# Optimization experiments

Measured on AMD Instinct MI355X. Metric: run time of the kernel, lower is better.

The kernel has to match this reference:

```python
"""Two-layer hybrid decoder trunk with parallel gated token mixers.

Each layer: x += W_o( sum_b sigmoid(gate_b(h)) * P_b(mixer_b(h)) ), h = RMSNorm(x), then x += SwiGLU(RMSNorm(x)).
Mixers (all causal, all fed by ONE combined input projection of h):
  A: RWKV-7 time mixing (data-dependent decay, generalised delta-rule matrix state)
  B: multi-scale causal pooling (windows 2/4/8/16, mean minus self, per-group linear, per-channel scale)
  C: short gated convolution  B * conv3(C * u)
  D: sliding-window (128) grouped-query attention with per-head sinks, QK-norm and rotary
Inputs:  x (BATCH, SEQ, D_MODEL) float32, positions (BATCH, SEQ) int32, stacked per-layer weights.
Output:  (BATCH, SEQ, D_MODEL).
"""
import jax, jax.numpy as jnp
from jax import lax

D_MODEL = 1024
BATCH = 16
SEQ = 4096
DEPTH = 2

RW_HEADS = 8
RW_HEAD_DIM = 64
RW_W = RW_HEADS * RW_HEAD_DIM
DECAY_LORA = 64
ICLR_LORA = 64
GATE_LORA = 128
LNX_EPS = 64e-5
RW_COLS = 3 * RW_W + DECAY_LORA + ICLR_LORA + GATE_LORA
POOL_GROUPS = 4
POOL_W = 512
POOL_GW = POOL_W // POOL_GROUPS
POOL_WINDOWS = (2, 4, 8, 16)
POOL_MAXW = 16
CONV_W = 512
CONV_K = 3
ATT_HQ = 8
ATT_HKV = 2
ATT_G = ATT_HQ // ATT_HKV
ATT_HD = 64
ATT_WINDOW = 128
ATT_BLOCK = 128
ROPE_THETA = 10000.0
ATT_COLS = (ATT_HQ + 2 * ATT_HKV) * ATT_HD
N_BRANCH = 4
GATE_COLS = N_BRANCH * D_MODEL
IN_COLS = RW_COLS + POOL_W + 3 * CONV_W + ATT_COLS + GATE_COLS
IN_SPLITS = (RW_COLS, RW_COLS + POOL_W, RW_COLS + POOL_W + 3 * CONV_W, RW_COLS + POOL_W + 3 * CONV_W + ATT_COLS)
D_FF = ((8 * D_MODEL // 3 + 255) // 256) * 256
NORM_EPS = 1e-6


def rms_norm(x, g):
    xf = x.astype(jnp.float32)
    y = xf * lax.rsqrt(jnp.mean(xf * xf, axis=-1, keepdims=True) + NORM_EPS)
    return (y * g.astype(jnp.float32)).astype(x.dtype)


def token_shift(u):
    return jnp.pad(u, ((0, 0), (1, 0), (0, 0)))[:, :-1]


def wkv7_scan(r, decay, k, v, kk, a):
    b, s, h, n = r.shape

    def step(state, inp):
        r_t, w_t, k_t, v_t, kk_t, a_t = inp
        s_kk = jnp.einsum('bhij,bhj->bhi', state, kk_t)
        state = (state * w_t[:, :, None, :]
                 - s_kk[..., None] * (kk_t * a_t)[:, :, None, :]
                 + v_t[..., None] * k_t[:, :, None, :])
        y_t = jnp.einsum('bhij,bhj->bhi', state, r_t)
        return state, y_t

    xs = tuple(jnp.moveaxis(t, 1, 0) for t in (r, decay, k, v, kk, a))
    state0 = jnp.zeros((b, h, n, n), jnp.float32)
    _, ys = lax.scan(step, state0, xs)
    return jnp.moveaxis(ys, 0, 1)


def rwkv7_mixer(p, mu, w_decay_up, w0, a_up, a0, g_up, k_k, k_a, r_k, lnx_g, lnx_b):
    dt = p.dtype
    b, s, _ = p.shape
    p = p.astype(jnp.float32)
    p = p + (token_shift(p) - p) * mu.astype(jnp.float32)
    r, k, v, wd, ad, gd = jnp.split(
        p, [RW_W, 2 * RW_W, 3 * RW_W, 3 * RW_W + DECAY_LORA, 3 * RW_W + DECAY_LORA + ICLR_LORA], axis=-1)
    w = -jax.nn.softplus(-(w0 + jnp.tanh(wd) @ w_decay_up)) - 0.5
    decay = jnp.exp(-jnp.exp(w))
    a = jax.nn.sigmoid(a0 + ad @ a_up)
    g = jax.nn.sigmoid(gd) @ g_up
    heads = lambda t: t.reshape(b, s, RW_HEADS, RW_HEAD_DIM)
    kk = heads(k * k_k)
    kk = kk / jnp.maximum(jnp.sqrt(jnp.sum(kk * kk, axis=-1, keepdims=True)), 1e-12)
    k = k * (1.0 + (a - 1.0) * k_a)
    rh, kh, vh, ah = heads(r), heads(k), heads(v), heads(a)
    y = wkv7_scan(rh, heads(decay), kh, vh, kk, ah)
    mean = jnp.mean(y, axis=-1, keepdims=True)
    var = jnp.mean(jnp.square(y - mean), axis=-1, keepdims=True)
    y = ((y - mean) * lax.rsqrt(var + LNX_EPS)).reshape(b, s, RW_W) * lnx_g + lnx_b
    bonus = jnp.sum(rh * kh * r_k.astype(jnp.float32), axis=-1, keepdims=True) * vh
    y = y + bonus.reshape(b, s, RW_W)
    return (y * g).astype(dt)


def pool_mixer(u, pool_w, pool_scale):
    dt = u.dtype
    b, s, _ = u.shape
    uf = u.astype(jnp.float32)
    cs = jnp.cumsum(uf, axis=1)
    cs_pad = jnp.pad(cs, ((0, 0), (POOL_MAXW, 0), (0, 0)))
    t = jnp.arange(s)
    outs = []
    for gi, win in enumerate(POOL_WINDOWS):
        sl = slice(gi * POOL_GW, (gi + 1) * POOL_GW)
        lag = cs_pad[:, POOL_MAXW - win:POOL_MAXW - win + s, sl]
        count = jnp.minimum(t + 1, win).astype(jnp.float32)[None, :, None]
        outs.append((cs[..., sl] - lag) / count - uf[..., sl])
    z = jnp.stack(outs, axis=2)
    z = jnp.einsum('bsgc,gcd->bsgd', z, pool_w.astype(jnp.float32)).reshape(b, s, POOL_W)
    return (z * pool_scale.astype(jnp.float32)).astype(dt)


def causal_depthwise_conv(u, w):
    c = u.shape[-1]
    return lax.conv_general_dilated(
        u, w[:, None, :].astype(u.dtype), window_strides=(1,), padding=[(CONV_K - 1, 0)],
        dimension_numbers=('NWC', 'WIO', 'NWC'), feature_group_count=c)


def short_conv_mixer(p, conv_w):
    b_gate, c_gate, u = jnp.split(p, [CONV_W, 2 * CONV_W], axis=-1)
    return b_gate * causal_depthwise_conv(c_gate * u, conv_w)


def rope(x, positions):
    half = x.shape[-1] // 2
    inv = ROPE_THETA ** (-jnp.arange(half, dtype=jnp.float32) * 2.0 / x.shape[-1])
    ang = positions.astype(jnp.float32)[..., None] * inv
    cos, sin = jnp.cos(ang)[:, :, None, :], jnp.sin(ang)[:, :, None, :]
    x1, x2 = x[..., :half], x[..., half:]
    return jnp.concatenate([x1 * cos - x2 * sin, x2 * cos + x1 * sin], axis=-1)


def swa_sink_attention(p, positions, q_norm_g, k_norm_g, sinks):
    dt = p.dtype
    b, s, _ = p.shape
    q, k, v = jnp.split(p, [ATT_HQ * ATT_HD, (ATT_HQ + ATT_HKV) * ATT_HD], axis=-1)
    q = rope(rms_norm(q.reshape(b, s, ATT_HQ, ATT_HD), q_norm_g).astype(jnp.float32), positions)
    k = rope(rms_norm(k.reshape(b, s, ATT_HKV, ATT_HD), k_norm_g).astype(jnp.float32), positions)
    v = v.reshape(b, s, ATT_HKV, ATT_HD).astype(jnp.float32)
    nb = s // ATT_BLOCK
    qb = q.reshape(b, nb, ATT_BLOCK, ATT_HKV, ATT_G, ATT_HD)

    def with_prev(t):
        t = t.reshape(b, nb, ATT_BLOCK, ATT_HKV, ATT_HD)
        prev = jnp.pad(t, ((0, 0), (1, 0), (0, 0), (0, 0), (0, 0)))[:, :-1]
        return jnp.concatenate([prev, t], axis=2)

    kc, vc = with_prev(k), with_prev(v)
    scores = jnp.einsum('bnqkgd,bnjkd->bnkgqj', qb, kc) * (ATT_HD ** -0.5)
    qi = jnp.arange(ATT_BLOCK)[:, None] + ATT_BLOCK
    kj = jnp.arange(2 * ATT_BLOCK)[None, :]
    dist = qi - kj
    band = (dist >= 0) & (dist < ATT_WINDOW)
    has_prev = (jnp.arange(nb)[:, None, None] > 0) | (kj >= ATT_BLOCK)[None]
    mask = band[None] & has_prev
    scores = jnp.where(mask[None, :, None, None], scores, -jnp.inf)
    sink = sinks.astype(jnp.float32).reshape(ATT_HKV, ATT_G)[None, None, :, :, None, None]
    m = jnp.maximum(jnp.max(scores, axis=-1, keepdims=True), sink)
    e = jnp.exp(scores - m)
    probs = e / (jnp.sum(e, axis=-1, keepdims=True) + jnp.exp(sink - m))
    o = jnp.einsum('bnkgqj,bnjkd->bnqkgd', probs, vc).reshape(b, s, ATT_HQ * ATT_HD)
    return o.astype(dt)


def setup_inputs(seed: int = 0) -> dict:
    key = jax.random.key(seed)
    ks = jax.random.split(key, 32)
    f32 = jnp.float32
    nrm = lambda i, shape, scale: jax.random.normal(ks[i], shape, f32) * scale
    L = DEPTH
    x = jax.random.normal(ks[0], (BATCH, SEQ, D_MODEL), f32)
    offset = jax.random.randint(ks[1], (BATCH, 1), 0, 1024, dtype=jnp.int32)
    positions = offset + jnp.arange(SEQ, dtype=jnp.int32)[None, :]
    return {
        'x': x,
        'positions': positions,
        'norm1_g': 1.0 + nrm(2, (L, D_MODEL), 0.02),
        'w_in': nrm(3, (L, D_MODEL, IN_COLS), D_MODEL ** -0.5),
        'shift_mu': jax.random.uniform(ks[4], (L, RW_COLS), f32),
        'w_decay_up': nrm(5, (L, DECAY_LORA, RW_W), 0.1 * DECAY_LORA ** -0.5),
        'w0': jax.random.uniform(ks[6], (L, RW_W), f32, -5.0, -0.5),
        'a_up': nrm(7, (L, ICLR_LORA, RW_W), ICLR_LORA ** -0.5),
        'a0': nrm(8, (L, RW_W), 0.1),
        'g_up': nrm(9, (L, GATE_LORA, RW_W), GATE_LORA ** -0.5),
        'k_k': 0.85 + nrm(10, (L, RW_W), 0.05),
        'k_a': 1.0 + nrm(11, (L, RW_W), 0.05),
        'r_k': nrm(12, (L, RW_HEADS, RW_HEAD_DIM), 0.1),
        'lnx_g': 1.0 + nrm(13, (L, RW_W), 0.02),
        'lnx_b': nrm(14, (L, RW_W), 0.02),
        'w_rwkv_out': nrm(15, (L, RW_W, D_MODEL), RW_W ** -0.5),
        'pool_w': nrm(16, (L, POOL_GROUPS, POOL_GW, POOL_GW), POOL_GW ** -0.5),
        'pool_scale': 1.0 + nrm(17, (L, POOL_W), 0.1),
        'w_pool_out': nrm(18, (L, POOL_W, D_MODEL), POOL_W ** -0.5),
        'conv_w': nrm(19, (L, CONV_K, CONV_W), CONV_K ** -0.5),
        'w_conv_out': nrm(20, (L, CONV_W, D_MODEL), CONV_W ** -0.5),
        'q_norm_g': 1.0 + nrm(21, (L, ATT_HD), 0.02),
        'k_norm_g': 1.0 + nrm(22, (L, ATT_HD), 0.02),
        'sinks': nrm(23, (L, ATT_HQ), 1.0),
        'w_attn_out': nrm(24, (L, ATT_HQ * ATT_HD, D_MODEL), (ATT_HQ * ATT_HD) ** -0.5),
        'w_o': nrm(25, (L, D_MODEL, D_MODEL), D_MODEL ** -0.5),
        'norm2_g': 1.0 + nrm(26, (L, D_MODEL), 0.02),
        'w_ffn_gate': nrm(27, (L, D_MODEL, D_FF), D_MODEL ** -0.5),
        'w_ffn_up': nrm(28, (L, D_MODEL, D_FF), D_MODEL ** -0.5),
        'w_ffn_down': nrm(29, (L, D_FF, D_MODEL), D_FF ** -0.5),
    }


def reference(x, positions, norm1_g, w_in, shift_mu, w_decay_up, w0, a_up, a0, g_up, k_k, k_a, r_k,
              lnx_g, lnx_b, w_rwkv_out, pool_w, pool_scale, w_pool_out, conv_w, w_conv_out,
              q_norm_g, k_norm_g, sinks, w_attn_out, w_o, norm2_g, w_ffn_gate, w_ffn_up, w_ffn_down):
    b, s, d = x.shape
    for i in range(DEPTH):
        h = rms_norm(x, norm1_g[i])
        p = h @ w_in[i]
        p_rw, p_pool, p_conv, p_att, p_gate = jnp.split(p, IN_SPLITS, axis=-1)
        y_a = rwkv7_mixer(p_rw, shift_mu[i], w_decay_up[i], w0[i], a_up[i], a0[i], g_up[i],
                          k_k[i], k_a[i], r_k[i], lnx_g[i], lnx_b[i]) @ w_rwkv_out[i]
        y_b = pool_mixer(p_pool, pool_w[i], pool_scale[i]) @ w_pool_out[i]
        y_c = short_conv_mixer(p_conv, conv_w[i]) @ w_conv_out[i]
        y_d = swa_sink_attention(p_att, positions, q_norm_g[i], k_norm_g[i], sinks[i]) @ w_attn_out[i]
        gates = jax.nn.sigmoid(p_gate.astype(jnp.float32)).reshape(b, s, N_BRANCH, d).astype(x.dtype)
        mixed = (gates[:, :, 0] * y_a + gates[:, :, 1] * y_b
                 + gates[:, :, 2] * y_c + gates[:, :, 3] * y_d)
        x = x + mixed @ w_o[i]
        h = rms_norm(x, norm2_g[i])
        x = x + (jax.nn.silu(h @ w_ffn_gate[i]) * (h @ w_ffn_up[i])) @ w_ffn_down[i]
    return x
```

## Files before the change

### kernel.hip

```cpp
#include <hip/hip_runtime.h>
#include <hip/hip_cooperative_groups.h>
#include <cstdio>
#include <cstdint>
namespace cg = cooperative_groups;

#define LAS __attribute__((address_space(3)))
typedef unsigned short bf16_t;
typedef short bf16x8 __attribute__((ext_vector_type(8)));
typedef float f32x4 __attribute__((ext_vector_type(4)));
typedef float f32x2 __attribute__((ext_vector_type(2)));
typedef unsigned u32x4 __attribute__((ext_vector_type(4)));
typedef unsigned u32x2 __attribute__((ext_vector_type(2)));

constexpr int MTOK = 65536, SEQ = 4096, DM = 1024, NL = 2;
constexpr int RWC = 1792, INC = 8704, DFF = 2816;
constexpr int NTHR = 512;
constexpr size_t MiB = 1u << 20;
constexpr size_t OW_IN = 0, OW_LORA = 8912896, OW_BR = OW_LORA + 393216, OW_O = OW_BR + 2097152, OW_GU = OW_O + 1048576, OW_D = OW_GU + 5767168, LW_ELEMS = OW_D + 2883584;
constexpr size_t WS_W = 0, WS_BONUS = 82 * MiB, WS_ROPE = 84 * MiB, WS_H = 92 * MiB, WS_M3 = 220 * MiB, WS_PRW = 412 * MiB, WS_PPOOL = 636 * MiB,
                 WS_PCONV = 700 * MiB, WS_PATT = 892 * MiB, WS_ALORA = 988 * MiB, WS_END = 1020 * MiB;
constexpr size_t WS_CTL = 81 * MiB;
constexpr size_t WS_LORA = 636 * MiB, WS_YRAW = 828 * MiB, WS_MA = 892 * MiB, WS_GSCR = 956 * MiB, WS_MIXED = 412 * MiB, WS_ACT = 220 * MiB;
static_assert(2 * LW_ELEMS * 2 <= 81 * MiB, "weights fit below the control words");
constexpr int LDS_BYTES = 147456;

struct Params { const void* in[30]; float* out; unsigned char* ws; int ph_lo, ph_hi; };

__device__ __forceinline__ unsigned cvt_pk_bf16(float lo, float hi) { unsigned r; asm volatile("v_cvt_pk_bf16_f32 %0, %1, %2" : "=v"(r) : "v"(lo), "v"(hi)); return r; }
__device__ __forceinline__ void unpack8(const u32x4 w, float (&f)[8]) {
    f[0] = __uint_as_float(w.x << 16); f[1] = __uint_as_float(w.x & 0xffff0000u); f[2] = __uint_as_float(w.y << 16); f[3] = __uint_as_float(w.y & 0xffff0000u);
    f[4] = __uint_as_float(w.z << 16); f[5] = __uint_as_float(w.z & 0xffff0000u); f[6] = __uint_as_float(w.w << 16); f[7] = __uint_as_float(w.w & 0xffff0000u);
}
__device__ __forceinline__ u32x4 pack8(const float (&f)[8]) { u32x4 w; w.x = cvt_pk_bf16(f[0], f[1]); w.y = cvt_pk_bf16(f[2], f[3]); w.z = cvt_pk_bf16(f[4], f[5]); w.w = cvt_pk_bf16(f[6], f[7]); return w; }
__device__ __forceinline__ u32x4 ld16(const bf16_t* p) { return *(const u32x4*)p; }
__device__ __forceinline__ void ld8f(const float* p, float (&f)[8]) { const f32x4 a = *(const f32x4*)p, b = *(const f32x4*)(p + 4); f[0] = a.x; f[1] = a.y; f[2] = a.z; f[3] = a.w; f[4] = b.x; f[5] = b.y; f[6] = b.z; f[7] = b.w; }
__device__ __forceinline__ float sigmoidf_(float x) { return 1.0f / (1.0f + __expf(-x)); }
__device__ __forceinline__ const void* karg(int idx) {
    const __attribute__((address_space(4))) unsigned long long* kp = (const __attribute__((address_space(4))) unsigned long long*)__builtin_amdgcn_kernarg_segment_ptr();
    asm volatile("" : "+s"(kp));
    return (const void*)kp[idx];
}
#define KWS ((unsigned char*)karg(31))
#define KOUT ((float*)karg(30))
__device__ __forceinline__ int tid_(int wv) { int t; asm volatile("v_mbcnt_lo_u32_b32 %0, -1, 0\n\tv_mbcnt_hi_u32_b32 %0, -1, %0" : "=v"(t)); return (wv << 6) | t; }
__device__ __forceinline__ int bid_() { int b = blockIdx.x; asm volatile("" : "+s"(b)); return b; }
__device__ __forceinline__ float dpp_sum8(float v) {
    v += __builtin_bit_cast(float, __builtin_amdgcn_mov_dpp(__builtin_bit_cast(int, v), 0xB1, 0xF, 0xF, true));
    v += __builtin_bit_cast(float, __builtin_amdgcn_mov_dpp(__builtin_bit_cast(int, v), 0x4E, 0xF, 0xF, true));
    v += __builtin_bit_cast(float, __builtin_amdgcn_mov_dpp(__builtin_bit_cast(int, v), 0x141, 0xF, 0xF, true));
    return v;
}

namespace pg {
constexpr int BM = 256, BK = 64, HALF = 128, HTB = HALF * BK * 2, NXCD = 8, WGM = 8;
__device__ __forceinline__ int lds_byte(int r, int c) { const int st = (r >> 4) * 2 + (c >> 5), rr = r & 15, cc = c & 31, ob = rr * 64 + cc * 2; return st * 1024 + (ob ^ (((ob >> 9) & 1) << 5)); }
__device__ __forceinline__ void stage_rc(int b, int& R, int& C) { const int st = b / 1024, sb = b % 1024, swz = sb ^ (((sb >> 9) & 1) << 5); R = (st >> 1) * 16 + swz / 64; C = (st & 1) * 32 + (swz % 64) / 2; }
__device__ __forceinline__ int perm32(int rho) { const int n = rho >> 4, i = rho & 15; return 8 * (i >> 2) + 4 * n + (i & 3); }

struct GUnit { const char* A; const char* B; unsigned lda2, ldb2; int nt, pm, pn, aux; };

__device__ __forceinline__ bool tile_order(int i, int G, int c, int nM, int nN, int& pm, int& pn) {
    const int nwg = nM * nN; const long L = (long)i * G + c; if (L >= nwg) return false;
    int wgid = (int)L; { const int q = nwg / NXCD, r = nwg % NXCD, xcd = wgid % NXCD, off = wgid / NXCD; wgid = (xcd < r ? xcd * (q + 1) : r * (q + 1) + (xcd - r) * q) + off; }
    const int nig = WGM * nN, gid = wgid / nig, fm = gid * WGM, gsz = (nM - fm) < WGM ? (nM - fm) : WGM;
    pm = fm + ((wgid % nig) % gsz); pn = (wgid % nig) / gsz; return true;
}
struct DenseSched {
    const char* A; const char* B; unsigned lda2, ldb2; int nt, nM, nN, G, c;
    __device__ __forceinline__ bool next(int i, GUnit& u) const {
        int pm, pn; if (!tile_order(i, G, c, nM, nN, pm, pn)) return false;
        u.A = A + (size_t)pm * 256 * lda2; u.B = B + (size_t)pn * 256 * ldb2; u.lda2 = lda2; u.ldb2 = ldb2; u.nt = nt; u.pm = pm; u.pn = pn; u.aux = 0; return true;
    }
};
struct BRSched {
    const char* H; const char* WIN; const char* MA; const char* M3; const char* WBR; int G, c;
    __device__ __forceinline__ bool next(int i, GUnit& u) const {
        int pm, pn; if (!tile_order(i >> 3, G, c, 256, 4, pm, pn)) return false;
        const int sub = i & 7, b = sub >> 1;
        if ((sub & 1) == 0) { u.A = H + (size_t)pm * 256 * 2048; u.lda2 = 2048; u.B = WIN + (size_t)(4608 + b * 1024 + pn * 256) * 2048; u.ldb2 = 2048; u.nt = 16; }
        else { if (b == 0) { u.A = MA + (size_t)pm * 256 * 1024; u.lda2 = 1024; } else { u.A = M3 + (size_t)(b - 1) * 1024 + (size_t)pm * 256 * 3072; u.lda2 = 3072; }
               u.B = WBR + (size_t)b * (1024 * 512 * 2) + (size_t)pn * 256 * 1024; u.ldb2 = 1024; u.nt = 8; }
        u.pm = pm; u.pn = pn; u.aux = sub; return true;
    }
};

template <class Epi, class Sched>
__device__ __forceinline__ void gemm_phase(LAS unsigned char* lds, const Sched& S, const Epi& E, const int wv) {
    const int tid = tid_(wv), wid = __builtin_amdgcn_readfirstlane(tid >> 6), lane = tid & 63, wr = wid >> 2, wc = wid & 3, fr = lane & 15, fq = lane >> 4;
    const size_t kstep = (size_t)(BK * 2);
    const unsigned ldsw = (unsigned)wid * 1024u;
    const int aoff = lds_byte(wr * 64 + fr, fq * 8), boff = lds_byte(wc * 32 + fr, fq * 8);
#define PG_SA(b, h) (((b) * 2 + (h)) * HTB)
#define PG_SB(b, h) ((4 + (b) * 2 + (h)) * HTB)
#define PG_STAGE(bufoff, gbase, voff, ld2) do { \
        __builtin_amdgcn_global_load_lds((const unsigned*)((const char*)(gbase) + (voff)), (LAS unsigned*)(lds + (bufoff) + ldsw), 16, 0, 0); \
        __builtin_amdgcn_global_load_lds((const unsigned*)((const char*)(gbase) + (size_t)64 * (ld2) + (voff)), (LAS unsigned*)(lds + (bufoff) + ldsw + 8192), 16, 0, 0); } while (0)
#define PG_LDA(dst, b, h) do { _Pragma("unroll") for (int m = 0; m < 4; ++m) _Pragma("unroll") for (int k = 0; k < 2; ++k) dst[m][k] = *(const LAS bf16x8*)(lds + PG_SA(b, h) + aoff + m * 2048 + k * 1024); } while (0)
#define PG_LDB(dst, b, h) do { _Pragma("unroll") for (int n = 0; n < 2; ++n) _Pragma("unroll") for (int k = 0; k < 2; ++k) dst[n][k] = *(const LAS bf16x8*)(lds + PG_SB(b, h) + boff + n * 2048 + k * 1024); } while (0)
#define PG_MMA(ai, bj, At, Bt) do { __builtin_amdgcn_s_setprio(1); _Pragma("unroll") for (int m = 0; m < 4; ++m) _Pragma("unroll") for (int n = 0; n < 2; ++n) _Pragma("unroll") for (int k = 0; k < 2; ++k) \
        acc[ai][bj][m][n] = __builtin_amdgcn_mfma_f32_16x16x32_bf16(Bt[n][k], At[m][k], acc[ai][bj][m][n], 0, 0, 0); __builtin_amdgcn_s_setprio(0); } while (0)
#define PG_WAIT_V(n) asm volatile("s_waitcnt vmcnt(" #n ")" ::: "memory")
#define PG_WAIT_L(n) asm volatile("s_waitcnt lgkmcnt(" #n ")" ::: "memory")
#define PG_BAR __builtin_amdgcn_s_barrier()
#define PG_SCHED __builtin_amdgcn_sched_barrier(0)
#define PG_BODY(a1, vA1, la1, a2, b2, vA2, vB2, la2, lb2) do { \
            const size_t hA1 = (size_t)128 * (la1), hA2 = (size_t)128 * (la2), hB2 = (size_t)128 * (lb2); \
            const char* a3 = (a2) + kstep; const char* b3 = (b2) + kstep; \
            PG_LDB(B0, 0, 0); PG_LDB(B1, 0, 1); PG_SCHED; PG_LDA(At, 0, 0); PG_STAGE(PG_SA(1, 1), (a1) + hA1, vA1, la1); \
            PG_WAIT_V(8); PG_WAIT_L(0); PG_BAR; PG_MMA(0, 0, At, B0); PG_MMA(0, 1, At, B1); PG_BAR; PG_SCHED; \
            PG_LDA(At, 0, 1); PG_STAGE(PG_SB(0, 0), (b2), vB2, lb2); PG_STAGE(PG_SB(0, 1), (b2) + hB2, vB2, lb2); PG_STAGE(PG_SA(0, 0), (a2), vA2, la2); \
            PG_WAIT_V(8); PG_WAIT_L(0); PG_BAR; PG_MMA(1, 0, At, B0); PG_MMA(1, 1, At, B1); PG_BAR; PG_SCHED; \
            PG_LDB(B0, 1, 0); PG_LDB(B1, 1, 1); PG_SCHED; PG_LDA(At, 1, 0); PG_STAGE(PG_SA(0, 1), (a2) + hA2, vA2, la2); \
            PG_WAIT_V(8); PG_WAIT_L(0); PG_BAR; PG_MMA(0, 0, At, B0); PG_MMA(0, 1, At, B1); PG_BAR; PG_SCHED; \
            PG_LDA(At, 1, 1); PG_STAGE(PG_SB(1, 0), b3, vB2, lb2); PG_STAGE(PG_SB(1, 1), b3 + hB2, vB2, lb2); PG_STAGE(PG_SA(1, 0), a3, vA2, la2); \
            PG_WAIT_V(8); PG_WAIT_L(0); PG_BAR; PG_MMA(1, 0, At, B0); PG_MMA(1, 1, At, B1); PG_BAR; PG_SCHED; } while (0)
    GUnit cur, nxt; int ui = 0;
    if (!S.next(0, cur)) return;
    f32x4 acc[2][2][4][2];
#pragma unroll
    for (int a = 0; a < 2; ++a)
#pragma unroll
        for (int b = 0; b < 2; ++b)
#pragma unroll
            for (int m = 0; m < 4; ++m)
#pragma unroll
                for (int n = 0; n < 2; ++n) acc[a][b][m][n] = (f32x4){0.f, 0.f, 0.f, 0.f};
    bf16x8 At[4][2], B0[2][2], B1[2][2];
    unsigned vAc, vBc;
    { int R0, C0; stage_rc(tid * 16, R0, C0); const int Rb0 = (R0 & ~31) + perm32(R0 & 31); vAc = (unsigned)R0 * cur.lda2 + (unsigned)C0 * 2u; vBc = (unsigned)Rb0 * cur.ldb2 + (unsigned)C0 * 2u; }
    {
        const char* cA = cur.A; const char* cB = cur.B; const size_t hA = (size_t)128 * cur.lda2, hB = (size_t)128 * cur.ldb2;
        PG_STAGE(PG_SB(0, 0), cB, vBc, cur.ldb2); PG_STAGE(PG_SB(0, 1), cB + hB, vBc, cur.ldb2); PG_STAGE(PG_SA(0, 0), cA, vAc, cur.lda2); PG_STAGE(PG_SA(0, 1), cA + hA, vAc, cur.lda2);
        if (wr == 1) PG_BAR;
        PG_WAIT_V(2); PG_BAR;
        PG_STAGE(PG_SB(1, 0), cB + kstep, vBc, cur.ldb2); PG_STAGE(PG_SA(1, 0), cA + kstep, vAc, cur.lda2); PG_STAGE(PG_SB(1, 1), cB + hB + kstep, vBc, cur.ldb2);
        PG_WAIT_V(6); PG_BAR;
    }
    for (;;) {
        const bool has_next = S.next(ui + 1, nxt);
        if (!has_next) nxt = cur;
        const int nt = cur.nt;
        const char* cA = cur.A; const char* cB = cur.B;
        for (int t = 0; t < nt - 2; t += 2)
            PG_BODY(cA + (size_t)(t + 1) * kstep, vAc, cur.lda2, cA + (size_t)(t + 2) * kstep, cB + (size_t)(t + 2) * kstep, vAc, vBc, cur.lda2, cur.ldb2);
        unsigned vAn, vBn;
        { int t2 = tid; asm volatile("" : "+v"(t2)); int R0, C0; stage_rc(t2 * 16, R0, C0); const int Rb0 = (R0 & ~31) + perm32(R0 & 31);
          vAn = (unsigned)R0 * nxt.lda2 + (unsigned)C0 * 2u; vBn = (unsigned)Rb0 * nxt.ldb2 + (unsigned)C0 * 2u; }
        PG_BODY(cA + (size_t)(nt - 1) * kstep, vAc, cur.lda2, nxt.A, nxt.B, vAn, vBn, nxt.lda2, nxt.ldb2);
        if (wr == 0) PG_BAR;
        E(acc, cur, wr, wc, fr, fq);
        if (!has_next) break;
#pragma unroll
        for (int a = 0; a < 2; ++a)
#pragma unroll
            for (int b = 0; b < 2; ++b)
#pragma unroll
                for (int m = 0; m < 4; ++m)
#pragma unroll
                    for (int n = 0; n < 2; ++n) acc[a][b][m][n] = (f32x4){0.f, 0.f, 0.f, 0.f};
        cur = nxt; vAc = vAn; vBc = vBn; ++ui;
        if (wr == 1) PG_BAR;
    }
    PG_WAIT_V(0);
    PG_BAR;
#undef PG_SA
#undef PG_SB
#undef PG_STAGE
#undef PG_LDA
#undef PG_LDB
#undef PG_MMA
#undef PG_WAIT_V
#undef PG_WAIT_L
#undef PG_BAR
#undef PG_SCHED
#undef PG_BODY
}

#define EPI_LOOP(...) \
    _Pragma("unroll") for (int ai = 0; ai < 2; ++ai) _Pragma("unroll") for (int m = 0; m < 4; ++m) _Pragma("unroll") for (int bj = 0; bj < 2; ++bj) { \
        const int row = u.pm * 256 + ai * 128 + wr * 64 + m * 16 + fr; const int tcol = bj * 128 + wc * 32 + 8 * fq; \
        const f32x4 v0 = acc[ai][bj][m][0], v1 = acc[ai][bj][m][1]; float v[8] = {v0[0], v0[1], v0[2], v0[3], v1[0], v1[1], v1[2], v1[3]}; __VA_ARGS__ }

struct EpiIn {
    bf16_t *prw, *ppool, *pconv, *patt;
    __device__ __forceinline__ void operator()(const f32x4 (&acc)[2][2][4][2], const GUnit& u, int wr, int wc, int fr, int fq) const {
        asm volatile("" : "+v"(fr), "+v"(fq));
        bf16_t* base; int ld, ct;
        if (u.pn < 7) { base = prw; ld = 1792; ct = u.pn; } else if (u.pn < 9) { base = ppool; ld = 512; ct = u.pn - 7; }
        else if (u.pn < 15) { base = pconv; ld = 1536; ct = u.pn - 9; } else { base = patt; ld = 768; ct = u.pn - 15; }
        EPI_LOOP({ *(u32x4*)(base + (size_t)row * ld + ct * 256 + tcol) = pack8(v); })
    }
};
struct EpiLora {
    bf16_t* out; const float* w0; const float* a0;
    __device__ __forceinline__ void operator()(const f32x4 (&acc)[2][2][4][2], const GUnit& u, int wr, int wc, int fr, int fq) const {
        asm volatile("" : "+v"(fr), "+v"(fq));
        const float* bias = u.pn < 2 ? w0 + u.pn * 256 : a0 + (u.pn - 2) * 256;
        const bool sg = u.pn < 4;
        float bv0[8], bv1[8];
        if (sg) { ld8f(bias + wc * 32 + 8 * fq, bv0); ld8f(bias + 128 + wc * 32 + 8 * fq, bv1); }
        EPI_LOOP({ if (sg) { _Pragma("unroll") for (int j = 0; j < 8; ++j) v[j] = sigmoidf_(v[j] + (bj ? bv1[j] : bv0[j])); }
                   *(u32x4*)(out + (size_t)row * 1536 + u.pn * 256 + tcol) = pack8(v); })
    }
};
struct EpiBR {
    u32x4* scr; bf16_t* mixed;
    __device__ __forceinline__ void operator()(const f32x4 (&acc)[2][2][4][2], const GUnit& u, int wr, int wc, int fr, int fq) const {
        asm volatile("" : "+v"(fr), "+v"(fq));
        const bool gate = (u.aux & 1) == 0; const bool first = (u.aux >> 1) == 0;
        const int tix = (wr * 4 + wc) * 64 + fq * 16 + fr;
        if (gate) {
            EPI_LOOP({ _Pragma("unroll") for (int j = 0; j < 8; ++j) v[j] = sigmoidf_(v[j]); scr[((ai * 4 + m) * 2 + bj) * 512 + tix] = pack8(v); })
        } else {
#pragma unroll
            for (int aq = 0; aq < 4; ++aq) {
                const int ai = aq >> 1, m0 = (aq & 1) * 2;
                u32x4 gq[4][2], oq[4][2];
#pragma unroll
                for (int m = m0; m < m0 + 2; ++m)
#pragma unroll
                    for (int bj = 0; bj < 2; ++bj) {
                        gq[m][bj] = scr[((ai * 4 + m) * 2 + bj) * 512 + tix];
                        const int row = u.pm * 256 + ai * 128 + wr * 64 + m * 16 + fr; const int tcol = bj * 128 + wc * 32 + 8 * fq;
                        if (!first) oq[m][bj] = *(const u32x4*)(mixed + (size_t)row * 1024 + u.pn * 256 + tcol);
                    }
#pragma unroll
                for (int m = m0; m < m0 + 2; ++m)
#pragma unroll
                    for (int bj = 0; bj < 2; ++bj) {
                        const int row = u.pm * 256 + ai * 128 + wr * 64 + m * 16 + fr; const int tcol = bj * 128 + wc * 32 + 8 * fq;
                        const f32x4 v0 = acc[ai][bj][m][0], v1 = acc[ai][bj][m][1]; float v[8] = {v0[0], v0[1], v0[2], v0[3], v1[0], v1[1], v1[2], v1[3]};
                        float g[8]; unpack8(gq[m][bj], g);
#pragma unroll
                        for (int j = 0; j < 8; ++j) v[j] *= g[j];
                        if (!first) { float o[8]; unpack8(oq[m][bj], o); _Pragma("unroll") for (int j = 0; j < 8; ++j) v[j] += o[j]; }
                        *(u32x4*)(mixed + (size_t)row * 1024 + u.pn * 256 + tcol) = pack8(v);
                    }
            }
        }
    }
};
struct EpiRes {
    const float* base; float* out;
    __device__ __forceinline__ void operator()(const f32x4 (&acc)[2][2][4][2], const GUnit& u, int wr, int wc, int fr, int fq) const {
        asm volatile("" : "+v"(fr), "+v"(fq));
#pragma unroll
        for (int aq = 0; aq < 4; ++aq) {
            const int ai = aq >> 1, m0 = (aq & 1) * 2;
            f32x4 b0[4][2], b1[4][2];
#pragma unroll
            for (int m = m0; m < m0 + 2; ++m)
#pragma unroll
                for (int bj = 0; bj < 2; ++bj) {
                    const size_t off = (size_t)(u.pm * 256 + ai * 128 + wr * 64 + m * 16 + fr) * 1024 + u.pn * 256 + bj * 128 + wc * 32 + 8 * fq;
                    b0[m][bj] = *(const f32x4*)(base + off); b1[m][bj] = *(const f32x4*)(base + off + 4);
                }
#pragma unroll
            for (int m = m0; m < m0 + 2; ++m)
#pragma unroll
                for (int bj = 0; bj < 2; ++bj) {
                    const size_t off = (size_t)(u.pm * 256 + ai * 128 + wr * 64 + m * 16 + fr) * 1024 + u.pn * 256 + bj * 128 + wc * 32 + 8 * fq;
                    *(f32x4*)(out + off) = b0[m][bj] + acc[ai][bj][m][0]; *(f32x4*)(out + off + 4) = b1[m][bj] + acc[ai][bj][m][1];
                }
        }
    }
};
struct EpiGU {
    bf16_t* act;
    __device__ __forceinline__ void operator()(const f32x4 (&acc)[2][2][4][2], const GUnit& u, int wr, int wc, int fr, int fq) const {
        asm volatile("" : "+v"(fr), "+v"(fq));
#pragma unroll
        for (int ai = 0; ai < 2; ++ai)
#pragma unroll
            for (int m = 0; m < 4; ++m) {
                const int row = u.pm * 256 + ai * 128 + wr * 64 + m * 16 + fr; const int col = u.pn * 128 + wc * 32 + 8 * fq;
                const f32x4 g0 = acc[ai][0][m][0], g1 = acc[ai][0][m][1], u0 = acc[ai][1][m][0], u1 = acc[ai][1][m][1];
                float v[8];
#pragma unroll
                for (int j = 0; j < 4; ++j) { v[j] = g0[j] * sigmoidf_(g0[j]) * u0[j]; v[4 + j] = g1[j] * sigmoidf_(g1[j]) * u1[j]; }
                *(u32x4*)(act + (size_t)row * DFF + col) = pack8(v);
            }
    }
};
}

__device__ __forceinline__ float wave_sum(float v) {
#pragma unroll
    for (int o = 1; o < 64; o <<= 1) v += __shfl_xor(v, o);
    return v;
}
__device__ __forceinline__ void transpose_item(const float* W, int ldw, int k0, int n0, bf16_t* WT, int drow0, int ldd, int dk0, LAS float* scr, int lane) {
#pragma unroll 8
    for (int i = 0; i < 32; ++i) { const int kk = 2 * i + (lane >> 5); scr[kk * 33 + (lane & 31)] = W[(size_t)(k0 + kk) * ldw + n0 + (lane & 31)]; }
    asm volatile("s_waitcnt lgkmcnt(0)" ::: "memory");
    const int c = lane & 7;
#pragma unroll
    for (int j = 0; j < 4; ++j) { const int n = (lane >> 3) + 8 * j; const LAS float* s = scr + (8 * c) * 33 + n;
        u32x4 o; o.x = cvt_pk_bf16(s[0 * 33], s[1 * 33]); o.y = cvt_pk_bf16(s[2 * 33], s[3 * 33]); o.z = cvt_pk_bf16(s[4 * 33], s[5 * 33]); o.w = cvt_pk_bf16(s[6 * 33], s[7 * 33]);
        *(u32x4*)(WT + (size_t)(drow0 + n) * ldd + dk0 + k0 + 8 * c) = o; }
    asm volatile("s_waitcnt lgkmcnt(0)" ::: "memory");
}

__device__ __forceinline__ void prologue_phase(const Params& p, LAS unsigned char* lds, const int wv) {
    const int tid = tid_(wv), lane = tid & 63, wave = __builtin_amdgcn_readfirstlane(tid >> 6);
    const int G = gridDim.x; const int gw = bid_() * 8 + wave, NGW = G * 8;
    LAS float* scr = (LAS float*)(lds + wave * 8448);
    bf16_t* Wb = (bf16_t*)(KWS + WS_W);
    constexpr int PER_LAYER = 4352 + 16 + 16 + 32 + 256 * 3 + 512 + 1408 * 3;
    for (int it = gw; it < NL * PER_LAYER; it += NGW) {
        const int l = it / PER_LAYER; int r = it % PER_LAYER;
        bf16_t* wl = Wb + (size_t)l * LW_ELEMS;
        const float* src; int K, N, ldd, dk0 = 0, mode = 0; bf16_t* dst; int rowoff = 0;
        if (r < 4352) { src = (const float*)karg(3) + (size_t)l * 1024 * INC; K = 1024; N = INC; dst = wl + OW_IN; ldd = 1024; }
        else if ((r -= 4352) < 16) { src = (const float*)karg(5) + (size_t)l * 64 * 512; K = 64; N = 512; dst = wl + OW_LORA; ldd = 256; }
        else if ((r -= 16) < 16) { src = (const float*)karg(7) + (size_t)l * 64 * 512; K = 64; N = 512; dst = wl + OW_LORA; ldd = 256; rowoff = 512; dk0 = 64; }
        else if ((r -= 16) < 32) { src = (const float*)karg(9) + (size_t)l * 128 * 512; K = 128; N = 512; dst = wl + OW_LORA; ldd = 256; rowoff = 1024; dk0 = 128; }
        else if ((r -= 32) < 256) { src = (const float*)karg(15) + (size_t)l * 512 * 1024; K = 512; N = 1024; dst = wl + OW_BR; ldd = 512; }
        else if ((r -= 256) < 256) { src = (const float*)karg(20) + (size_t)l * 512 * 1024; K = 512; N = 1024; dst = wl + OW_BR + 2 * 524288; ldd = 512; }
        else if ((r -= 256) < 256) { src = (const float*)karg(24) + (size_t)l * 512 * 1024; K = 512; N = 1024; dst = wl + OW_BR + 3 * 524288; ldd = 512; }
        else if ((r -= 256) < 512) { src = (const float*)karg(25) + (size_t)l * 1024 * 1024; K = 1024; N = 1024; dst = wl + OW_O; ldd = 1024; }
        else if ((r -= 512) < 1408) { src = (const float*)karg(27) + (size_t)l * 1024 * DFF; K = 1024; N = DFF; dst = wl + OW_GU; ldd = 1024; mode = 1; }
        else if ((r -= 1408) < 1408) { src = (const float*)karg(28) + (size_t)l * 1024 * DFF; K = 1024; N = DFF; dst = wl + OW_GU; ldd = 1024; mode = 2; }
        else { r -= 1408; src = (const float*)karg(29) + (size_t)l * DFF * 1024; K = DFF; N = 1024; dst = wl + OW_D; ldd = DFF; }
        const int nblk = N / 32, kb = r / nblk, nb = r % nblk, n0 = nb * 32;
        int drow0 = rowoff + n0;
        if (mode) drow0 = (n0 >> 7) * 256 + (n0 & 127) + (mode == 2 ? 128 : 0);
        transpose_item(src, N, kb * 64, n0, dst, drow0, ldd, dk0, scr, lane);
    }
    const int gt = bid_() * NTHR + tid, NGT = G * NTHR;
    for (int idx = gt; idx < NL * 1536 * 32; idx += NGT) {
        const int l = idx / (1536 * 32), r = idx % (1536 * 32), row = r >> 5, kc = (r & 31) * 8;
        const bool diag = row < 512 ? (kc < 64) : row < 1024 ? (kc >= 64 && kc < 128) : (kc >= 128);
        if (!diag) *(u32x4*)(Wb + (size_t)l * LW_ELEMS + OW_LORA + (size_t)row * 256 + kc) = (u32x4){0u, 0u, 0u, 0u};
    }
    for (int idx = gt; idx < NL * 1024 * 64; idx += NGT) {
        const int l = idx >> 16, r = idx & 65535, n = r & 1023, k0 = (r >> 10) * 8, g = k0 >> 7;
        const float* pw = (const float*)karg(16) + (size_t)l * 65536 + (size_t)g * 16384 + (size_t)(k0 & 127) * 128;
        const float* sc = (const float*)karg(17) + l * 512 + g * 128;
        const float* wo = (const float*)karg(18) + (size_t)l * 512 * 1024 + (size_t)g * 128 * 1024 + n;
        float a[8] = {0.f, 0.f, 0.f, 0.f, 0.f, 0.f, 0.f, 0.f};
        for (int j = 0; j < 128; ++j) { const float w = sc[j] * wo[(size_t)j * 1024];
#pragma unroll
            for (int i = 0; i < 8; ++i) a[i] += pw[i * 128 + j] * w; }
        *(u32x4*)(Wb + (size_t)l * LW_ELEMS + OW_BR + 524288 + (size_t)n * 512 + k0) = pack8(a);
    }
    _Float16* rope = (_Float16*)(KWS + WS_ROPE);
    const int* pos = (const int*)karg(1);
    for (int idx = gt; idx < MTOK * 32; idx += NGT) {
        const int m = idx >> 5, i = idx & 31;
        const float inv = powf(10000.0f, -(float)i * 2.0f / 64.0f);
        const float ang = (float)pos[m] * inv;
        rope[(size_t)m * 64 + i] = (_Float16)cosf(ang); rope[(size_t)m * 64 + 32 + i] = (_Float16)sinf(ang);
    }
}

__device__ __forceinline__ void norm_phase(const float* x, const float* g, bf16_t* out, const int wv) {
    const int tid = tid_(wv), lane = tid & 63, wave = tid >> 6;
    f32x4 gv[4];
#pragma unroll
    for (int j = 0; j < 4; ++j) gv[j] = *((const f32x4*)g + lane + 64 * j);
    for (int m = bid_() * 8 + wave; m < MTOK; m += gridDim.x * 8) {
        const f32x4* xr = (const f32x4*)(x + (size_t)m * DM) + lane;
        f32x4 v[4]; float s = 0.f;
#pragma unroll
        for (int j = 0; j < 4; ++j) { v[j] = xr[64 * j]; s += (v[j].x * v[j].x + v[j].y * v[j].y) + (v[j].z * v[j].z + v[j].w * v[j].w); }
        const float rstd = 1.0f / sqrtf(wave_sum(s) * (1.0f / DM) + 1e-6f);
        u32x2* o = (u32x2*)(out + (size_t)m * DM) + lane;
#pragma unroll
        for (int j = 0; j < 4; ++j) { u32x2 w; w.x = cvt_pk_bf16(v[j].x * rstd * gv[j].x, v[j].y * rstd * gv[j].y); w.y = cvt_pk_bf16(v[j].z * rstd * gv[j].z, v[j].w * rstd * gv[j].w); o[64 * j] = w; }
    }
}

__device__ __forceinline__ u32x4 qk_prep(const u32x4 raw, const float* g, const _Float16* rp, int c, float scale) {
    float x[8]; unpack8(raw, x);
    float ss = 0.f;
#pragma unroll
    for (int j = 0; j < 8; ++j) ss += x[j] * x[j];
    ss = dpp_sum8(ss);
    const float rstd = 1.0f / sqrtf(ss * (1.0f / 64.0f) + 1e-6f);
    float gg[8]; ld8f(g + c * 8, gg);
    const int ci = (c & 3) * 8;
    float o[8];
#pragma unroll
    for (int j = 0; j < 8; ++j) {
        const float y = x[j] * rstd * gg[j];
        const float pr = __shfl_xor(y, 4);
        const float cs = (float)rp[ci + j], sn = (float)rp[32 + ci + j];
        o[j] = (c < 4 ? y * cs - pr * sn : y * cs + pr * sn) * scale;
    }
    return pack8(o);
}

__device__ __forceinline__ void attn_item(const Params& p, int l, int item, LAS unsigned char* lds, const int wv) {
    const int tid = tid_(wv), lane = tid & 63, wave = __builtin_amdgcn_readfirstlane(tid >> 6), fr = lane & 15, fq = lane >> 4;
    const int b = item >> 6, kvh = (item >> 5) & 1, nbk = item & 31;
    const int tok0 = b * SEQ + nbk * 128;
    const bf16_t* PATT = (const bf16_t*)(KWS + WS_PATT);
    bf16_t* M3 = (bf16_t*)(KWS + WS_M3);
    const _Float16* rope = (const _Float16*)(KWS + WS_ROPE);
    const float* qg = (const float*)karg(21) + l * 64; const float* kg = (const float*)karg(22) + l * 64;
    LAS bf16_t* Ks = (LAS bf16_t*)lds;
    LAS bf16_t* Vt = (LAS bf16_t*)(lds + 36864);
    LAS bf16_t* Qs = (LAS bf16_t*)(lds + 70656);
    const int c = tid & 7;
#pragma unroll 1
    for (int pass = 0; pass < 4; ++pass) {
        const int row = pass * 64 + (tid >> 3); const int tokk = tok0 - 128 + row; const bool valid = (nbk > 0) || (row >= 128);
        u32x4 kraw = (u32x4){0u, 0u, 0u, 0u}, vraw = kraw;
        const int tk = valid ? tokk : tok0;
        if (valid) { kraw = ld16(PATT + (size_t)tokk * 768 + 512 + kvh * 64 + c * 8); vraw = ld16(PATT + (size_t)tokk * 768 + 640 + kvh * 64 + c * 8); }
        const u32x4 kp = qk_prep(kraw, kg, rope + (size_t)tk * 64, c, 1.0f);
        *(LAS u32x4*)(Ks + row * 72 + c * 8) = kp;
        LAS bf16_t* vp = Vt + (c * 8) * 264 + row;
        vp[0 * 264] = (bf16_t)(vraw.x & 0xffffu); vp[1 * 264] = (bf16_t)(vraw.x >> 16); vp[2 * 264] = (bf16_t)(vraw.y & 0xffffu); vp[3 * 264] = (bf16_t)(vraw.y >> 16);
        vp[4 * 264] = (bf16_t)(vraw.z & 0xffffu); vp[5 * 264] = (bf16_t)(vraw.z >> 16); vp[6 * 264] = (bf16_t)(vraw.w & 0xffffu); vp[7 * 264] = (bf16_t)(vraw.w >> 16);
    }
#pragma unroll 1
    for (int pass = 0; pass < 8; ++pass) {
        const int row = pass * 64 + (tid >> 3); const int g = row >> 7, ql = row & 127; const int tokq = tok0 + ql; const int hq = kvh * 4 + g;
        const u32x4 qraw = ld16(PATT + (size_t)tokq * 768 + hq * 64 + c * 8);
        *(LAS u32x4*)(Qs + row * 72 + c * 8) = qk_prep(qraw, qg, rope + (size_t)tokq * 64, c, 0.125f);
    }
    __syncthreads();
    const int g = wave >> 1; const int hq = kvh * 4 + g;
    const float sink = ((const float*)karg(23))[l * 8 + hq];
#pragma unroll 1
    for (int pp = 0; pp < 2; ++pp) {
        const int ql0 = (wave & 1) * 64 + pp * 32;
        f32x4 sacc[10][2];
#pragma unroll
        for (int n = 0; n < 10; ++n) { sacc[n][0] = (f32x4){0.f, 0.f, 0.f, 0.f}; sacc[n][1] = sacc[n][0]; }
#pragma unroll
        for (int kk2 = 0; kk2 < 2; ++kk2) {
            const bf16x8 q0 = *(const LAS bf16x8*)(Qs + (g * 128 + ql0 + fr) * 72 + 32 * kk2 + 8 * fq);
            const bf16x8 q1 = *(const LAS bf16x8*)(Qs + (g * 128 + ql0 + 16 + fr) * 72 + 32 * kk2 + 8 * fq);
#pragma unroll
            for (int n = 0; n < 10; ++n) {
                const bf16x8 kf = *(const LAS bf16x8*)(Ks + (ql0 + 16 * n + fr) * 72 + 32 * kk2 + 8 * fq);
                sacc[n][0] = __builtin_amdgcn_mfma_f32_16x16x32_bf16(kf, q0, sacc[n][0], 0, 0, 0);
                sacc[n][1] = __builtin_amdgcn_mfma_f32_16x16x32_bf16(kf, q1, sacc[n][1], 0, 0, 0);
            }
        }
        u32x2 pb[10][2];
#pragma unroll
        for (int mq = 0; mq < 2; ++mq) {
            const int qi = 128 + ql0 + 16 * mq + fr;
            float mx = -__builtin_inff();
#pragma unroll
            for (int n = 0; n < 10; ++n)
#pragma unroll
                for (int j = 0; j < 4; ++j) {
                    const int kj = ql0 + 16 * n + 4 * fq + j; const int dist = qi - kj;
                    const bool ok = (dist >= 0) && (dist < 128) && ((nbk > 0) || (kj >= 128));
                    const float s = ok ? sacc[n][mq][j] : -__builtin_inff();
                    sacc[n][mq][j] = s; mx = fmaxf(mx, s);
                }
            mx = fmaxf(mx, __shfl_xor(mx, 16)); mx = fmaxf(mx, __shfl_xor(mx, 32));
            const float mf = fmaxf(mx, sink);
            float sum = 0.f;
#pragma unroll
            for (int n = 0; n < 10; ++n)
#pragma unroll
                for (int j = 0; j < 4; ++j) { const float e = __expf(sacc[n][mq][j] - mf); sacc[n][mq][j] = e; sum += e; }
            sum += __shfl_xor(sum, 16); sum += __shfl_xor(sum, 32);
            const float inv = 1.0f / (sum + __expf(sink - mf));
#pragma unroll
            for (int n = 0; n < 10; ++n) { pb[n][mq].x = cvt_pk_bf16(sacc[n][mq][0] * inv, sacc[n][mq][1] * inv); pb[n][mq].y = cvt_pk_bf16(sacc[n][mq][2] * inv, sacc[n][mq][3] * inv); }
        }
        f32x4 oacc[4][2];
#pragma unroll
        for (int dt = 0; dt < 4; ++dt) { oacc[dt][0] = (f32x4){0.f, 0.f, 0.f, 0.f}; oacc[dt][1] = oacc[dt][0]; }
#pragma unroll
        for (int kc = 0; kc < 5; ++kc) {
            const u32x4 p0 = (u32x4){pb[2 * kc][0].x, pb[2 * kc][0].y, pb[2 * kc + 1][0].x, pb[2 * kc + 1][0].y};
            const u32x4 p1 = (u32x4){pb[2 * kc][1].x, pb[2 * kc][1].y, pb[2 * kc + 1][1].x, pb[2 * kc + 1][1].y};
#pragma unroll
            for (int dt = 0; dt < 4; ++dt) {
                const LAS bf16_t* vrow = Vt + (16 * dt + fr) * 264 + ql0 + 32 * kc + 4 * fq;
                const u32x2 va = *(const LAS u32x2*)vrow, vb = *(const LAS u32x2*)(vrow + 16);
                const u32x4 vv = (u32x4){va.x, va.y, vb.x, vb.y};
                oacc[dt][0] = __builtin_amdgcn_mfma_f32_16x16x32_bf16(__builtin_bit_cast(bf16x8, vv), __builtin_bit_cast(bf16x8, p0), oacc[dt][0], 0, 0, 0);
                oacc[dt][1] = __builtin_amdgcn_mfma_f32_16x16x32_bf16(__builtin_bit_cast(bf16x8, vv), __builtin_bit_cast(bf16x8, p1), oacc[dt][1], 0, 0, 0);
            }
        }
#pragma unroll
        for (int mq = 0; mq < 2; ++mq)
#pragma unroll
            for (int dt = 0; dt < 4; ++dt) {
                const int ql = ql0 + 16 * mq + fr;
                u32x2 w; w.x = cvt_pk_bf16(oacc[dt][mq][0], oacc[dt][mq][1]); w.y = cvt_pk_bf16(oacc[dt][mq][2], oacc[dt][mq][3]);
                *(u32x2*)(M3 + (size_t)(tok0 + ql) * 1536 + 1024 + hq * 64 + 16 * dt + 4 * fq) = w;
            }
    }
    __syncthreads();
}

__device__ __forceinline__ void mix1_phase(const Params& p, int l, LAS unsigned char* lds, const int wv) {
    const int tid = tid_(wv), G = gridDim.x;
    for (int item = bid_(); item < 1024; item += G) attn_item(p, l, item, lds, wv);
    const int gt = bid_() * NTHR + tid, NGT = G * NTHR;
    const bf16_t* PRW = (const bf16_t*)(KWS + WS_PRW); const bf16_t* PPOOL = (const bf16_t*)(KWS + WS_PPOOL); const bf16_t* PCONV = (const bf16_t*)(KWS + WS_PCONV);
    bf16_t* M3 = (bf16_t*)(KWS + WS_M3); bf16_t* AL = (bf16_t*)(KWS + WS_ALORA);
    const float* mu = (const float*)karg(4) + l * RWC;
    for (int idx = gt; idx < MTOK * 32; idx += NGT) {
        const int m = idx >> 5, c8 = (idx & 31) * 8, t = m & (SEQ - 1);
        float cur[8], prv[8], mm[8], o[8];
        unpack8(ld16(PRW + (size_t)m * RWC + 1536 + c8), cur);
        if (t > 0) unpack8(ld16(PRW + (size_t)(m - 1) * RWC + 1536 + c8), prv); else { _Pragma("unroll") for (int j = 0; j < 8; ++j) prv[j] = 0.f; }
        ld8f(mu + 1536 + c8, mm);
#pragma unroll
        for (int j = 0; j < 8; ++j) { const float s = cur[j] + (prv[j] - cur[j]) * mm[j];
            o[j] = c8 < 64 ? (1.0f - 2.0f / (__expf(2.0f * s) + 1.0f)) : (c8 < 128 ? s : sigmoidf_(s)); }
        *(u32x4*)(AL + (size_t)m * 256 + c8) = pack8(o);
    }
    const float* cw = (const float*)karg(19) + l * 3 * 512;
    for (int idx = gt; idx < MTOK * 64; idx += NGT) {
        const int m = idx >> 6, c8 = (idx & 63) * 8, t = m & (SEQ - 1);
        float bg[8], a[8] = {0.f, 0.f, 0.f, 0.f, 0.f, 0.f, 0.f, 0.f};
        unpack8(ld16(PCONV + (size_t)m * 1536 + c8), bg);
#pragma unroll
        for (int k = 0; k < 3; ++k) {
            if (t - 2 + k >= 0) { float cc[8], uu[8], ww[8];
                unpack8(ld16(PCONV + (size_t)(m - 2 + k) * 1536 + 512 + c8), cc); unpack8(ld16(PCONV + (size_t)(m - 2 + k) * 1536 + 1024 + c8), uu); ld8f(cw + k * 512 + c8, ww);
#pragma unroll
                for (int j = 0; j < 8; ++j) a[j] += ww[j] * (cc[j] * uu[j]); }
        }
#pragma unroll
        for (int j = 0; j < 8; ++j) a[j] *= bg[j];
        *(u32x4*)(M3 + (size_t)m * 1536 + 512 + c8) = pack8(a);
    }
    for (int idx = gt; idx < MTOK * 64; idx += NGT) {
        const int m = idx >> 6, c8 = (idx & 63) * 8, t = m & (SEQ - 1);
        const int win = 2 << (c8 >> 7);
        float u0[8], s[8];
        unpack8(ld16(PPOOL + (size_t)m * 512 + c8), u0);
#pragma unroll
        for (int j = 0; j < 8; ++j) s[j] = u0[j];
        for (int d = 1; d < win; ++d) { if (t - d >= 0) { float uu[8]; unpack8(ld16(PPOOL + (size_t)(m - d) * 512 + c8), uu);
#pragma unroll
                for (int j = 0; j < 8; ++j) s[j] += uu[j]; } }
        const float ic = 1.0f / (float)(t + 1 < win ? t + 1 : win);
#pragma unroll
        for (int j = 0; j < 8; ++j) s[j] = s[j] * ic - u0[j];
        *(u32x4*)(M3 + (size_t)m * 1536 + c8) = pack8(s);
    }
}

constexpr int TC = 32, NCH = SEQ / TC, SROW = 352;
__device__ __forceinline__ float dpp_sum16(float v) {
    v += __builtin_bit_cast(float, __builtin_amdgcn_mov_dpp(__builtin_bit_cast(int, v), 0xB1, 0xF, 0xF, true));
    v += __builtin_bit_cast(float, __builtin_amdgcn_mov_dpp(__builtin_bit_cast(int, v), 0x4E, 0xF, 0xF, true));
    v += __builtin_bit_cast(float, __builtin_amdgcn_mov_dpp(__builtin_bit_cast(int, v), 0x141, 0xF, 0xF, true));
    v += __builtin_bit_cast(float, __builtin_amdgcn_mov_dpp(__builtin_bit_cast(int, v), 0x140, 0xF, 0xF, true));
    return v;
}
__device__ __forceinline__ void scan_phase(const Params& p, int l, LAS unsigned char* lds, const int wv) {
    const int tid = tid_(wv), lane = tid & 63, wave = __builtin_amdgcn_readfirstlane(tid >> 6);
    const bf16_t* PRW = (const bf16_t*)(KWS + WS_PRW); const bf16_t* LORA = (const bf16_t*)(KWS + WS_LORA);
    bf16_t* YRAW = (bf16_t*)(KWS + WS_YRAW); float* BONUS = (float*)(KWS + WS_BONUS);
    LAS float* inb = (LAS float*)lds;
    LAS float* yb = inb + 2 * TC * SROW;
    for (int item = bid_(); item < 256; item += gridDim.x) {
        const int chain = item >> 1, half = item & 1, b = chain >> 3, head = chain & 7;
        const int pt = tid - 256, t_l = (pt >> 3) & 31, cgi = pt & 7, c0 = cgi * 8, ch = head * 64 + c0;
        const float* mu = (const float*)karg(4) + l * RWC + ch; const float* ckk = (const float*)karg(10) + l * 512 + ch; const float* cka = (const float*)karg(11) + l * 512 + ch; const float* crk = (const float*)karg(12) + l * 512 + ch;
        u32x4 raw[8], rawb[8];
        const bf16_t* prw0 = PRW + ((size_t)b * SEQ + t_l) * RWC + ch; const bf16_t* lor0 = LORA + ((size_t)b * SEQ + t_l) * 1536 + ch;
#define SCAN_LOAD(dst, n_) do { const bf16_t* q_ = prw0 + (size_t)(n_) * TC * RWC; const bf16_t* lq_ = lor0 + (size_t)(n_) * TC * 1536; \
            dst[0] = ld16(q_); dst[1] = ld16(q_ + 512); dst[2] = ld16(q_ + 1024); \
            if ((n_) * TC + t_l > 0) { dst[3] = ld16(q_ - RWC); dst[4] = ld16(q_ - RWC + 512); dst[5] = ld16(q_ - RWC + 1024); } \
            else { dst[3] = (u32x4){0u, 0u, 0u, 0u}; dst[4] = dst[3]; dst[5] = dst[3]; } \
            dst[6] = ld16(lq_); dst[7] = ld16(lq_ + 512); } while (0)
        if (wave >= 4) {
            SCAN_LOAD(raw, 0);
        }
        const int seg = lane & 15, rg = lane >> 4, rr0 = (wave & 3) * 8 + rg * 2;
        f32x2 Sa0 = (f32x2){0.f, 0.f}, Sa1 = Sa0, Sb0 = Sa0, Sb1 = Sa0;
#pragma unroll 1
        for (int n2 = 0; n2 <= NCH + 1; n2 += 2) {
        { const int n = n2;
            if (wave >= 4) {
                if (n >= 2) {
                    const LAS float* ys = yb + (n & 1) * TC * 32 + t_l * 32 + cgi * 4;
                    const f32x4 yv = *(const LAS f32x4*)ys;
                    u32x2 w; w.x = cvt_pk_bf16(yv[0], yv[1]); w.y = cvt_pk_bf16(yv[2], yv[3]);
                    *(u32x2*)(YRAW + (size_t)(b * SEQ + (n - 2) * TC + t_l) * 512 + head * 64 + half * 32 + cgi * 4) = w;
                }
                if (n < NCH) {
                    if (n + 1 < NCH) SCAN_LOAD(rawb, n + 1);
                    const size_t m = (size_t)b * SEQ + n * TC + t_l;
                    float mur[8], muk[8], muv[8], kkc[8], kac[8], rkc[8];
                    ld8f(mu, mur); ld8f(mu + 512, muk); ld8f(mu + 1024, muv); ld8f(ckk, kkc); ld8f(cka, kac); ld8f(crk, rkc);
                    float r[8], k[8], v[8], rp[8], kp[8], vp[8], sl[8], al[8];
                    unpack8(raw[0], r); unpack8(raw[1], k); unpack8(raw[2], v); unpack8(raw[3], rp); unpack8(raw[4], kp); unpack8(raw[5], vp); unpack8(raw[6], sl); unpack8(raw[7], al);
                    float kkr[8], ss = 0.f, bon = 0.f, dec[8], kpr[8];
#pragma unroll
                    for (int j = 0; j < 8; ++j) {
                        r[j] = r[j] + (rp[j] - r[j]) * mur[j]; k[j] = k[j] + (kp[j] - k[j]) * muk[j]; v[j] = v[j] + (vp[j] - v[j]) * muv[j];
                        dec[j] = __expf(-0.6065306597126334f * sl[j]);
                        kkr[j] = k[j] * kkc[j]; ss += kkr[j] * kkr[j];
                        kpr[j] = k[j] * (1.0f + (al[j] - 1.0f) * kac[j]);
                        bon += r[j] * kpr[j] * rkc[j];
                    }
                    ss = dpp_sum8(ss); bon = dpp_sum8(bon);
                    const float inrm = 1.0f / fmaxf(sqrtf(ss), 1e-12f);
                    LAS float* dst = inb + (n & 1) * TC * SROW + t_l * SROW + c0;
                    f32x4 w0, w1;
                    w0 = (f32x4){kkr[0] * inrm, kkr[1] * inrm, kkr[2] * inrm, kkr[3] * inrm}; w1 = (f32x4){kkr[4] * inrm, kkr[5] * inrm, kkr[6] * inrm, kkr[7] * inrm};
                    *(LAS f32x4*)(dst) = w0; *(LAS f32x4*)(dst + 4) = w1;
                    *(LAS f32x4*)(dst + 192) = (f32x4){w0[0] * al[0], w0[1] * al[1], w0[2] * al[2], w0[3] * al[3]}; *(LAS f32x4*)(dst + 196) = (f32x4){w1[0] * al[4], w1[1] * al[5], w1[2] * al[6], w1[3] * al[7]};
                    *(LAS f32x4*)(dst + 64) = (f32x4){dec[0], dec[1], dec[2], dec[3]}; *(LAS f32x4*)(dst + 68) = (f32x4){dec[4], dec[5], dec[6], dec[7]};
                    *(LAS f32x4*)(dst + 128) = (f32x4){kpr[0], kpr[1], kpr[2], kpr[3]}; *(LAS f32x4*)(dst + 132) = (f32x4){kpr[4], kpr[5], kpr[6], kpr[7]};
                    *(LAS f32x4*)(dst + 256) = (f32x4){r[0], r[1], r[2], r[3]}; *(LAS f32x4*)(dst + 260) = (f32x4){r[4], r[5], r[6], r[7]};
                    if ((cgi >> 2) == half) { LAS float* vd = inb + (n & 1) * TC * SROW + t_l * SROW + 320 + (c0 - 32 * half);
                        *(LAS f32x4*)(vd) = (f32x4){v[0], v[1], v[2], v[3]}; *(LAS f32x4*)(vd + 4) = (f32x4){v[4], v[5], v[6], v[7]}; }
                    if (half == 0 && cgi == 0) BONUS[m * 8 + head] = bon;
                }
            } else if (n >= 1 && n <= NCH) {
                const LAS float* src = inb + ((n - 1) & 1) * TC * SROW + seg * 4;
                const LAS float* vsrc = inb + ((n - 1) & 1) * TC * SROW + 320 + rr0;
                LAS float* yd = yb + ((n - 1) & 1) * TC * 32 + rr0;
#define SCAN_RD2(q_, tl_) do { const LAS float* s_ = src + (tl_) * SROW; kkq[q_] = *(const LAS f32x4*)(s_); dcq[q_] = *(const LAS f32x4*)(s_ + 64); kpq[q_] = *(const LAS f32x4*)(s_ + 128); \
                    bvq[q_] = *(const LAS f32x4*)(s_ + 192); rvq[q_] = *(const LAS f32x4*)(s_ + 256); vvq[q_] = *(const LAS f32x2*)(vsrc + (tl_) * SROW); } while (0)
                f32x4 kkq[4], dcq[4], kpq[4], bvq[4], rvq[4]; f32x2 vvq[4];
                SCAN_RD2(0, 0); SCAN_RD2(1, 1);
#pragma unroll 1
                for (int tl4 = 0; tl4 < TC; tl4 += 4) {
                    float yA[4], yB[4];
#pragma unroll
                    for (int u = 0; u < 4; ++u) {
                        { const int tn = tl4 + u + 2 < TC ? tl4 + u + 2 : TC - 1; SCAN_RD2((u + 2) & 3, tn); }
                        const f32x4 kk = kkq[u], dc = dcq[u], kp = kpq[u], bv = bvq[u], rv = rvq[u]; const f32x2 vv = vvq[u];
                        const f32x2 kk0 = (f32x2){kk[0], kk[1]}, kk1 = (f32x2){kk[2], kk[3]};
                        const f32x2 kp0 = (f32x2){kp[0], kp[1]}, kp1 = (f32x2){kp[2], kp[3]}, bv0 = (f32x2){bv[0], bv[1]}, bv1 = (f32x2){bv[2], bv[3]};
                        const f32x2 dc0 = (f32x2){dc[0], dc[1]}, dc1 = (f32x2){dc[2], dc[3]};
                        const f32x2 r0 = (f32x2){rv[0], rv[1]}, r1 = (f32x2){rv[2], rv[3]};
                        const f32x2 va = (f32x2){vv.x, vv.x}, vb = (f32x2){vv.y, vv.y};
                        f32x2 da = Sa0 * kk0; da += Sa1 * kk1; f32x2 db = Sb0 * kk0; db += Sb1 * kk1;
                        const float saa = dpp_sum16(da.x + da.y), sab = dpp_sum16(db.x + db.y);
                        const f32x2 na = (f32x2){-saa, -saa}, nb = (f32x2){-sab, -sab};
                        Sa0 = Sa0 * dc0 + (va * kp0 + na * bv0); Sa1 = Sa1 * dc1 + (va * kp1 + na * bv1);
                        Sb0 = Sb0 * dc0 + (vb * kp0 + nb * bv0); Sb1 = Sb1 * dc1 + (vb * kp1 + nb * bv1);
                        f32x2 ya = Sa0 * r0; ya += Sa1 * r1; f32x2 yb2 = Sb0 * r0; yb2 += Sb1 * r1;
                        yA[u] = dpp_sum16(ya.x + ya.y); yB[u] = dpp_sum16(yb2.x + yb2.y);
                    }
                    const float y0 = seg == 0 ? yA[0] : seg == 1 ? yA[1] : seg == 2 ? yA[2] : yA[3];
                    const float y1 = seg == 0 ? yB[0] : seg == 1 ? yB[1] : seg == 2 ? yB[2] : yB[3];
                    if (seg < 4) *(LAS f32x2*)(yd + (tl4 + seg) * 32) = (f32x2){y0, y1};
                }
#undef SCAN_RD2
            }
            __syncthreads();
        }
        { const int n = n2 + 1;
            if (wave >= 4) {
                if (n >= 2) {
                    const LAS float* ys = yb + (n & 1) * TC * 32 + t_l * 32 + cgi * 4;
                    const f32x4 yv = *(const LAS f32x4*)ys;
                    u32x2 w; w.x = cvt_pk_bf16(yv[0], yv[1]); w.y = cvt_pk_bf16(yv[2], yv[3]);
                    *(u32x2*)(YRAW + (size_t)(b * SEQ + (n - 2) * TC + t_l) * 512 + head * 64 + half * 32 + cgi * 4) = w;
                }
                if (n < NCH) {
                    if (n + 1 < NCH) SCAN_LOAD(raw, n + 1);
                    const size_t m = (size_t)b * SEQ + n * TC + t_l;
                    float mur[8], muk[8], muv[8], kkc[8], kac[8], rkc[8];
                    ld8f(mu, mur); ld8f(mu + 512, muk); ld8f(mu + 1024, muv); ld8f(ckk, kkc); ld8f(cka, kac); ld8f(crk, rkc);
                    float r[8], k[8], v[8], rp[8], kp[8], vp[8], sl[8], al[8];
                    unpack8(rawb[0], r); unpack8(rawb[1], k); unpack8(rawb[2], v); unpack8(rawb[3], rp); unpack8(rawb[4], kp); unpack8(rawb[5], vp); unpack8(rawb[6], sl); unpack8(rawb[7], al);
                    float kkr[8], ss = 0.f, bon = 0.f, dec[8], kpr[8];
#pragma unroll
                    for (int j = 0; j < 8; ++j) {
                        r[j] = r[j] + (rp[j] - r[j]) * mur[j]; k[j] = k[j] + (kp[j] - k[j]) * muk[j]; v[j] = v[j] + (vp[j] - v[j]) * muv[j];
                        dec[j] = __expf(-0.6065306597126334f * sl[j]);
                        kkr[j] = k[j] * kkc[j]; ss += kkr[j] * kkr[j];
                        kpr[j] = k[j] * (1.0f + (al[j] - 1.0f) * kac[j]);
                        bon += r[j] * kpr[j] * rkc[j];
                    }
                    ss = dpp_sum8(ss); bon = dpp_sum8(bon);
                    const float inrm = 1.0f / fmaxf(sqrtf(ss), 1e-12f);
                    LAS float* dst = inb + (n & 1) * TC * SROW + t_l * SROW + c0;
                    f32x4 w0, w1;
                    w0 = (f32x4){kkr[0] * inrm, kkr[1] * inrm, kkr[2] * inrm, kkr[3] * inrm}; w1 = (f32x4){kkr[4] * inrm, kkr[5] * inrm, kkr[6] * inrm, kkr[7] * inrm};
                    *(LAS f32x4*)(dst) = w0; *(LAS f32x4*)(dst + 4) = w1;
                    *(LAS f32x4*)(dst + 192) = (f32x4){w0[0] * al[0], w0[1] * al[1], w0[2] * al[2], w0[3] * al[3]}; *(LAS f32x4*)(dst + 196) = (f32x4){w1[0] * al[4], w1[1] * al[5], w1[2] * al[6], w1[3] * al[7]};
                    *(LAS f32x4*)(dst + 64) = (f32x4){dec[0], dec[1], dec[2], dec[3]}; *(LAS f32x4*)(dst + 68) = (f32x4){dec[4], dec[5], dec[6], dec[7]};
                    *(LAS f32x4*)(dst + 128) = (f32x4){kpr[0], kpr[1], kpr[2], kpr[3]}; *(LAS f32x4*)(dst + 132) = (f32x4){kpr[4], kpr[5], kpr[6], kpr[7]};
                    *(LAS f32x4*)(dst + 256) = (f32x4){r[0], r[1], r[2], r[3]}; *(LAS f32x4*)(dst + 260) = (f32x4){r[4], r[5], r[6], r[7]};
                    if ((cgi >> 2) == half) { LAS float* vd = inb + (n & 1) * TC * SROW + t_l * SROW + 320 + (c0 - 32 * half);
                        *(LAS f32x4*)(vd) = (f32x4){v[0], v[1], v[2], v[3]}; *(LAS f32x4*)(vd + 4) = (f32x4){v[4], v[5], v[6], v[7]}; }
                    if (half == 0 && cgi == 0) BONUS[m * 8 + head] = bon;
                }
            } else if (n >= 1 && n <= NCH) {
                const LAS float* src = inb + ((n - 1) & 1) * TC * SROW + seg * 4;
                const LAS float* vsrc = inb + ((n - 1) & 1) * TC * SROW + 320 + rr0;
                LAS float* yd = yb + ((n - 1) & 1) * TC * 32 + rr0;
#define SCAN_RD2(q_, tl_) do { const LAS float* s_ = src + (tl_) * SROW; kkq[q_] = *(const LAS f32x4*)(s_); dcq[q_] = *(const LAS f32x4*)(s_ + 64); kpq[q_] = *(const LAS f32x4*)(s_ + 128); \
                    bvq[q_] = *(const LAS f32x4*)(s_ + 192); rvq[q_] = *(const LAS f32x4*)(s_ + 256); vvq[q_] = *(const LAS f32x2*)(vsrc + (tl_) * SROW); } while (0)
                f32x4 kkq[4], dcq[4], kpq[4], bvq[4], rvq[4]; f32x2 vvq[4];
                SCAN_RD2(0, 0); SCAN_RD2(1, 1);
#pragma unroll 1
                for (int tl4 = 0; tl4 < TC; tl4 += 4) {
                    float yA[4], yB[4];
#pragma unroll
                    for (int u = 0; u < 4; ++u) {
                        { const int tn = tl4 + u + 2 < TC ? tl4 + u + 2 : TC - 1; SCAN_RD2((u + 2) & 3, tn); }
                        const f32x4 kk = kkq[u], dc = dcq[u], kp = kpq[u], bv = bvq[u], rv = rvq[u]; const f32x2 vv = vvq[u];
                        const f32x2 kk0 = (f32x2){kk[0], kk[1]}, kk1 = (f32x2){kk[2], kk[3]};
                        const f32x2 kp0 = (f32x2){kp[0], kp[1]}, kp1 = (f32x2){kp[2], kp[3]}, bv0 = (f32x2){bv[0], bv[1]}, bv1 = (f32x2){bv[2], bv[3]};
                        const f32x2 dc0 = (f32x2){dc[0], dc[1]}, dc1 = (f32x2){dc[2], dc[3]};
                        const f32x2 r0 = (f32x2){rv[0], rv[1]}, r1 = (f32x2){rv[2], rv[3]};
                        const f32x2 va = (f32x2){vv.x, vv.x}, vb = (f32x2){vv.y, vv.y};
                        f32x2 da = Sa0 * kk0; da += Sa1 * kk1; f32x2 db = Sb0 * kk0; db += Sb1 * kk1;
                        const float saa = dpp_sum16(da.x + da.y), sab = dpp_sum16(db.x + db.y);
                        const f32x2 na = (f32x2){-saa, -saa}, nb = (f32x2){-sab, -sab};
                        Sa0 = Sa0 * dc0 + (va * kp0 + na * bv0); Sa1 = Sa1 * dc1 + (va * kp1 + na * bv1);
                        Sb0 = Sb0 * dc0 + (vb * kp0 + nb * bv0); Sb1 = Sb1 * dc1 + (vb * kp1 + nb * bv1);
                        f32x2 ya = Sa0 * r0; ya += Sa1 * r1; f32x2 yb2 = Sb0 * r0; yb2 += Sb1 * r1;
                        yA[u] = dpp_sum16(ya.x + ya.y); yB[u] = dpp_sum16(yb2.x + yb2.y);
                    }
                    const float y0 = seg == 0 ? yA[0] : seg == 1 ? yA[1] : seg == 2 ? yA[2] : yA[3];
                    const float y1 = seg == 0 ? yB[0] : seg == 1 ? yB[1] : seg == 2 ? yB[2] : yB[3];
                    if (seg < 4) *(LAS f32x2*)(yd + (tl4 + seg) * 32) = (f32x2){y0, y1};
                }
#undef SCAN_RD2
            }
            __syncthreads();
        }
        }
#undef SCAN_LOAD
    }
}

__device__ __forceinline__ void post_phase(const Params& p, int l, const int wv) {
    const int gt = bid_() * NTHR + tid_(wv), NGT = gridDim.x * NTHR;
    const bf16_t* PRW = (const bf16_t*)(KWS + WS_PRW); const bf16_t* LORA = (const bf16_t*)(KWS + WS_LORA); const bf16_t* YRAW = (const bf16_t*)(KWS + WS_YRAW);
    const float* BONUS = (const float*)(KWS + WS_BONUS); bf16_t* MA = (bf16_t*)(KWS + WS_MA);
    const float* muv = (const float*)karg(4) + l * RWC + 1024; const float* lg = (const float*)karg(13) + l * 512; const float* lb = (const float*)karg(14) + l * 512;
    for (int idx = gt; idx < MTOK * 64; idx += NGT) {
        const int m = idx >> 6, c = (idx & 63) * 8, head = c >> 6, t = m & (SEQ - 1);
        float y[8], cur[8], prv[8], mm[8], g[8], gg[8], bb[8], o[8];
        unpack8(ld16(YRAW + (size_t)m * 512 + c), y);
        float s = 0.f;
#pragma unroll
        for (int j = 0; j < 8; ++j) s += y[j];
        const float mean = dpp_sum8(s) * (1.0f / 64.0f);
        float q = 0.f;
#pragma unroll
        for (int j = 0; j < 8; ++j) { y[j] -= mean; q += y[j] * y[j]; }
        const float rstd = 1.0f / sqrtf(dpp_sum8(q) * (1.0f / 64.0f) + 64e-5f);
        unpack8(ld16(PRW + (size_t)m * RWC + 1024 + c), cur);
        if (t > 0) unpack8(ld16(PRW + (size_t)(m - 1) * RWC + 1024 + c), prv); else { _Pragma("unroll") for (int j = 0; j < 8; ++j) prv[j] = 0.f; }
        ld8f(muv + c, mm); ld8f(lg + c, gg); ld8f(lb + c, bb);
        unpack8(ld16(LORA + (size_t)m * 1536 + 1024 + c), g);
        const float bon = BONUS[(size_t)m * 8 + head];
#pragma unroll
        for (int j = 0; j < 8; ++j) { const float vs = cur[j] + (prv[j] - cur[j]) * mm[j]; o[j] = (y[j] * rstd * gg[j] + bb[j] + bon * vs) * g[j]; }
        *(u32x4*)(MA + (size_t)m * 512 + c) = pack8(o);
    }
}


#define XB_TMO      128
#define XB_XCNT(j)  (256  + 64 * (j))
#define XB_XSUB(j)  (1280 + 64 * (j))
#define XB_XGEN(j)  (2304 + 64 * (j))
#define XB_TOP      3328
#define XB_TOPGEN   3392
#define XCD_BAR_WORDS 3456
#define XB_SPIN_CAP (1u << 18)
__device__ __forceinline__ unsigned xb_ld(unsigned* p)              { return __hip_atomic_load(p, __ATOMIC_RELAXED, __HIP_MEMORY_SCOPE_AGENT); }
__device__ __forceinline__ unsigned xb_add(unsigned* p, unsigned v) { return __hip_atomic_fetch_add(p, v, __ATOMIC_RELAXED, __HIP_MEMORY_SCOPE_AGENT); }
__device__ __forceinline__ unsigned xb_xcc_id() { return (unsigned)__builtin_amdgcn_s_getreg((3 << 11) | 20) & 0xFu; }
#define XB_SPIN(cond, bar) do { unsigned _sp = 0; while (cond) { __builtin_amdgcn_s_sleep(1); \
    if ((++_sp & 255u) == 0u) { if (xb_ld(&(bar)[XB_TMO])) break; if (_sp > XB_SPIN_CAP) { atomicAdd(&(bar)[XB_TMO], 1u); break; } } } } while (0)
struct XcdBarrier { unsigned* bar; unsigned x; volatile LAS unsigned* st; };
__device__ __forceinline__ void xcd_barrier_complete(unsigned* bar, unsigned x, unsigned& nloc, unsigned& nx) {
    const unsigned G = gridDim.x * gridDim.y * gridDim.z;
    unsigned sum, cnt, mine, sp = 0u;
    for (;;) {
        sum = 0u; cnt = 0u; mine = 0u;
#pragma unroll
        for (unsigned j = 0; j < 16; ++j) { const unsigned c = xb_ld(&bar[XB_XCNT(j)]); sum += c; cnt += (c > 0u) ? 1u : 0u; mine = (j == x) ? c : mine; }
        if (sum == G) break;
        __builtin_amdgcn_s_sleep(1);
        if ((++sp & 255u) == 0u) { if (xb_ld(&bar[XB_TMO])) break; if (sp > XB_SPIN_CAP) { atomicAdd(&bar[XB_TMO], 1u); break; } }
    }
    nloc = mine > 0u ? mine : 1u; nx = cnt > 0u ? cnt : 1u;
}
__device__ __forceinline__ void xcd_barrier(const XcdBarrier& b, const int wv) {
    asm volatile("s_waitcnt vmcnt(0)" ::: "memory");
    __syncthreads();
    if (tid_(wv) == 0) {
        unsigned* bar = b.bar;
        __builtin_amdgcn_s_waitcnt(0);
        unsigned nloc = b.st[0], nx = b.st[1];
        if (nloc == 0u) { xcd_barrier_complete(bar, b.x, nloc, nx); b.st[0] = nloc; b.st[1] = nx; }
        const unsigned old = xb_add(&bar[XB_XSUB(b.x)], 1u);
        const unsigned gen = old / nloc;
        if (old + 1u == (gen + 1u) * nloc) {
            __builtin_amdgcn_fence(__ATOMIC_RELEASE, "agent");
            asm volatile("s_waitcnt vmcnt(0)" ::: "memory");
            const unsigned og = xb_add(&bar[XB_TOP], 1u);
            const unsigned tg = og / nx;
            if (og + 1u == (tg + 1u) * nx) xb_add(&bar[XB_TOPGEN], 1u);
            else XB_SPIN(xb_ld(&bar[XB_TOPGEN]) == tg, bar);
            __builtin_amdgcn_fence(__ATOMIC_ACQUIRE, "agent");
            xb_add(&bar[XB_XGEN(b.x)], 1u);
            asm volatile("s_waitcnt vmcnt(0)" ::: "memory");
        } else {
            XB_SPIN(xb_ld(&bar[XB_XGEN(b.x)]) == gen, bar);
            __builtin_amdgcn_fence(__ATOMIC_ACQUIRE, "agent");
            asm volatile("s_waitcnt vmcnt(0)" ::: "memory");
        }
    }
    __syncthreads();
}

__global__ void __launch_bounds__(NTHR, 2) hybrid_fwd(Params p) {
    extern __shared__ __attribute__((aligned(16))) unsigned char lds_raw[];
    LAS unsigned char* lds = (LAS unsigned char*)lds_raw;
    cg::grid_group grid = cg::this_grid();
    const int wv = __builtin_amdgcn_readfirstlane((int)threadIdx.x >> 6);
    const int G = gridDim.x;
    const int lo = p.ph_lo, hi = p.ph_hi;
#define RUN(k) (lo <= (k) && (k) < hi)
#ifndef REPEAT_MASK
#define REPEAT_MASK 0
#endif
#define REP(k) _Pragma("unroll 1") for (int rep_ = 0; rep_ < 1 + ((REPEAT_MASK >> (k)) & 1); ++rep_)
#define SYNC(k) do { if (RUN(k) && RUN((k) + 1)) xcd_barrier(xbar, wv); } while (0)
    XcdBarrier xbar; xbar.bar = (unsigned*)(KWS + WS_CTL); xbar.x = xb_xcc_id(); xbar.st = (volatile LAS unsigned*)(lds + LDS_BYTES - 16);
    { const int t0 = tid_(wv); if (t0 < 2) xbar.st[t0] = 0u;
      if (bid_() == 0) for (int i = t0; i < XCD_BAR_WORDS; i += NTHR) xbar.bar[i] = 0u; }
    if (RUN(0)) {
        prologue_phase(p, lds, wv);
        norm_phase((const float*)karg(0), (const float*)karg(2), (bf16_t*)(KWS + WS_H), wv);
    }
    if (RUN(0) && RUN(1)) { grid.sync(); if (tid_(wv) == 0) (void)xb_add(&xbar.bar[XB_XCNT(xbar.x)], 1u); }
#pragma unroll 1
    for (int l = 0; l < NL; ++l) {
        const int pb = 1 + 11 * l;
        const char* wl = (const char*)(KWS + WS_W) + (size_t)l * LW_ELEMS * 2;
        if (RUN(pb + 0)) REP(0) {
            pg::DenseSched S{(const char*)(KWS + WS_H), wl + OW_IN * 2, 2048u, 2048u, 16, 256, 18, G, bid_()};
            pg::EpiIn E{(bf16_t*)(KWS + WS_PRW), (bf16_t*)(KWS + WS_PPOOL), (bf16_t*)(KWS + WS_PCONV), (bf16_t*)(KWS + WS_PATT)};
            pg::gemm_phase(lds, S, E, wv);
        }
        SYNC(pb + 0);
        if (RUN(pb + 1)) REP(1) mix1_phase(p, l, lds, wv);
        SYNC(pb + 1);
        if (RUN(pb + 2)) REP(2) {
            pg::DenseSched S{(const char*)(KWS + WS_ALORA), wl + OW_LORA * 2, 512u, 512u, 4, 256, 6, G, bid_()};
            pg::EpiLora E{(bf16_t*)(KWS + WS_LORA), (const float*)karg(6) + l * 512, (const float*)karg(8) + l * 512};
            pg::gemm_phase(lds, S, E, wv);
        }
        SYNC(pb + 2);
        if (RUN(pb + 3)) REP(3) scan_phase(p, l, lds, wv);
        SYNC(pb + 3);
        if (RUN(pb + 4)) REP(4) post_phase(p, l, wv);
        SYNC(pb + 4);
        if (RUN(pb + 5)) REP(5) {
            const int c = bid_();
            pg::BRSched S{(const char*)(KWS + WS_H), wl + OW_IN * 2, (const char*)(KWS + WS_MA), (const char*)(KWS + WS_M3), wl + OW_BR * 2, G, c};
            pg::EpiBR E{(u32x4*)(KWS + WS_GSCR + (size_t)c * 131072), (bf16_t*)(KWS + WS_MIXED)};
            pg::gemm_phase(lds, S, E, wv);
        }
        SYNC(pb + 5);
        if (RUN(pb + 6)) {
            pg::DenseSched S{(const char*)(KWS + WS_MIXED), wl + OW_O * 2, 2048u, 2048u, 16, 256, 4, G, bid_()};
            pg::EpiRes E{l == 0 ? (const float*)karg(0) : (const float*)KOUT, KOUT};
            pg::gemm_phase(lds, S, E, wv);
        }
        SYNC(pb + 6);
        if (RUN(pb + 7)) REP(7) norm_phase(KOUT, (const float*)karg(26) + l * DM, (bf16_t*)(KWS + WS_H), wv);
        SYNC(pb + 7);
        if (RUN(pb + 8)) REP(8) {
            pg::DenseSched S{(const char*)(KWS + WS_H), wl + OW_GU * 2, 2048u, 2048u, 16, 256, 22, G, bid_()};
            pg::EpiGU E{(bf16_t*)(KWS + WS_ACT)};
            pg::gemm_phase(lds, S, E, wv);
        }
        SYNC(pb + 8);
        if (RUN(pb + 9)) {
            pg::DenseSched S{(const char*)(KWS + WS_ACT), wl + OW_D * 2, (unsigned)(DFF * 2), (unsigned)(DFF * 2), 44, 256, 4, G, bid_()};
            pg::EpiRes E{(const float*)KOUT, KOUT};
            pg::gemm_phase(lds, S, E, wv);
        }
        SYNC(pb + 9);
        if (RUN(pb + 10) && l + 1 < NL) norm_phase(KOUT, (const float*)karg(2) + (l + 1) * DM, (bf16_t*)(KWS + WS_H), wv);
        SYNC(pb + 10);
    }
#undef RUN
#undef SYNC
}

constexpr int N_PHASES = 1 + 11 * NL - 1;

extern "C" void kernel_launch(void* const* d_in, const int* in_sizes, int n_in, void* d_out, int out_size, void* d_ws, size_t ws_size, hipStream_t stream) {
    static int grid = 0;
    if (grid == 0) {
        if (n_in != 30 || out_size != MTOK * DM || ws_size < WS_END) { fprintf(stderr, "kernel_launch: unexpected shapes (n_in %d out %d ws %zu)\n", n_in, out_size, ws_size); grid = -1; return; }
        int dev = 0, cus = 0, per_cu = 0;
        (void)hipGetDevice(&dev); (void)hipDeviceGetAttribute(&cus, hipDeviceAttributeMultiprocessorCount, dev);
        (void)hipFuncSetAttribute((const void*)hybrid_fwd, hipFuncAttributeMaxDynamicSharedMemorySize, LDS_BYTES);
        (void)hipOccupancyMaxActiveBlocksPerMultiprocessor(&per_cu, (const void*)hybrid_fwd, NTHR, LDS_BYTES);
        if (per_cu < 1) { fprintf(stderr, "kernel_launch: occupancy query says %d blocks/CU\n", per_cu); per_cu = 1; }
        (void)hipGetLastError();
        grid = cus;
    }
    if (grid < 0) return;
    Params p{};
    for (int i = 0; i < 30; ++i) p.in[i] = d_in[i];
    p.out = (float*)d_out; p.ws = (unsigned char*)d_ws;
#ifdef MULTI_LAUNCH
    for (int ph = 0; ph < N_PHASES; ++ph) { p.ph_lo = ph; p.ph_hi = ph + 1; hipLaunchKernelGGL(hybrid_fwd, dim3(grid), dim3(NTHR), LDS_BYTES, stream, p); }
#else
    p.ph_lo = 0; p.ph_hi = N_PHASES;
    void* args[] = {&p};
    hipError_t e = hipLaunchCooperativeKernel((const void*)hybrid_fwd, dim3(grid), dim3(NTHR), args, LDS_BYTES, stream);
    if (e != hipSuccess) fprintf(stderr, "cooperative launch failed: %s (grid %d)\n", hipGetErrorString(e), grid);
#endif
}
```

Baseline: 8.815 ms.

## Fuse RMSNorm into residual GEMM epilogues; restructure mix and attention-prep loops

The standalone RMSNorm phases are removed. The residual GEMM epilogues now write gamma-scaled bf16 activations and atomically accumulate per-row sums of squares, and the following GEMM epilogues apply the rsqrt row scale. This drops two grid-wide syncs and one full activation pass per layer, at the cost of extra atomics and a workspace region that must be zeroed. Separately, the conv/pool/lora-shift mix loops now process runs of 32 tokens with sliding-window reuse, and the attention K/V/Q staging batches its global loads, including rope, before the LDS writes.

```diff
diff --git a/kernel.hip b/kernel.hip
--- a/kernel.hip
+++ b/kernel.hip
@@ -20,6 +20,7 @@
 constexpr size_t WS_W = 0, WS_BONUS = 82 * MiB, WS_ROPE = 84 * MiB, WS_H = 92 * MiB, WS_M3 = 220 * MiB, WS_PRW = 412 * MiB, WS_PPOOL = 636 * MiB,
                  WS_PCONV = 700 * MiB, WS_PATT = 892 * MiB, WS_ALORA = 988 * MiB, WS_END = 1020 * MiB;
 constexpr size_t WS_CTL = 81 * MiB;
+constexpr size_t WS_SSQ = 81 * MiB + 65536;
 constexpr size_t WS_LORA = 636 * MiB, WS_YRAW = 828 * MiB, WS_MA = 892 * MiB, WS_GSCR = 956 * MiB, WS_MIXED = 412 * MiB, WS_ACT = 220 * MiB;
 static_assert(2 * LW_ELEMS * 2 <= 81 * MiB, "weights fit below the control words");
 constexpr int LDS_BYTES = 147456;
@@ -144,11 +145,11 @@
         for (int t = 0; t < nt - 2; t += 2)
             PG_BODY(cA + (size_t)(t + 1) * kstep, vAc, cur.lda2, cA + (size_t)(t + 2) * kstep, cB + (size_t)(t + 2) * kstep, vAc, vBc, cur.lda2, cur.ldb2);
         unsigned vAn, vBn;
-        { int t2 = tid; asm volatile("" : "+v"(t2)); int R0, C0; stage_rc(t2 * 16, R0, C0); const int Rb0 = (R0 & ~31) + perm32(R0 & 31);
+        { const int t2 = tid_(wv); int R0, C0; stage_rc(t2 * 16, R0, C0); const int Rb0 = (R0 & ~31) + perm32(R0 & 31);
           vAn = (unsigned)R0 * nxt.lda2 + (unsigned)C0 * 2u; vBn = (unsigned)Rb0 * nxt.ldb2 + (unsigned)C0 * 2u; }
         PG_BODY(cA + (size_t)(nt - 1) * kstep, vAc, cur.lda2, nxt.A, nxt.B, vAn, vBn, nxt.lda2, nxt.ldb2);
         if (wr == 0) PG_BAR;
-        E(acc, cur, wr, wc, fr, fq);
+        { const int te = tid_(wv); E(acc, cur, wr, wc, te & 15, (te >> 4) & 3); }
         if (!has_next) break;
 #pragma unroll
         for (int a = 0; a < 2; ++a)
@@ -182,13 +183,14 @@
         const f32x4 v0 = acc[ai][bj][m][0], v1 = acc[ai][bj][m][1]; float v[8] = {v0[0], v0[1], v0[2], v0[3], v1[0], v1[1], v1[2], v1[3]}; __VA_ARGS__ }
 
 struct EpiIn {
-    bf16_t *prw, *ppool, *pconv, *patt;
+    bf16_t *prw, *ppool, *pconv, *patt; const float* ssq;
     __device__ __forceinline__ void operator()(const f32x4 (&acc)[2][2][4][2], const GUnit& u, int wr, int wc, int fr, int fq) const {
         asm volatile("" : "+v"(fr), "+v"(fq));
         bf16_t* base; int ld, ct;
         if (u.pn < 7) { base = prw; ld = 1792; ct = u.pn; } else if (u.pn < 9) { base = ppool; ld = 512; ct = u.pn - 7; }
         else if (u.pn < 15) { base = pconv; ld = 1536; ct = u.pn - 9; } else { base = patt; ld = 768; ct = u.pn - 15; }
-        EPI_LOOP({ *(u32x4*)(base + (size_t)row * ld + ct * 256 + tcol) = pack8(v); })
+        EPI_LOOP({ if (ssq) { const float rs = 1.0f / sqrtf(ssq[row] * (1.0f / 1024.0f) + 1e-6f); _Pragma("unroll") for (int j = 0; j < 8; ++j) v[j] *= rs; }
+                   *(u32x4*)(base + (size_t)row * ld + ct * 256 + tcol) = pack8(v); })
     }
 };
 struct EpiLora {
@@ -204,13 +206,14 @@
     }
 };
 struct EpiBR {
-    u32x4* scr; bf16_t* mixed;
+    u32x4* scr; bf16_t* mixed; const float* ssq;
     __device__ __forceinline__ void operator()(const f32x4 (&acc)[2][2][4][2], const GUnit& u, int wr, int wc, int fr, int fq) const {
         asm volatile("" : "+v"(fr), "+v"(fq));
         const bool gate = (u.aux & 1) == 0; const bool first = (u.aux >> 1) == 0;
         const int tix = (wr * 4 + wc) * 64 + fq * 16 + fr;
         if (gate) {
-            EPI_LOOP({ _Pragma("unroll") for (int j = 0; j < 8; ++j) v[j] = sigmoidf_(v[j]); scr[((ai * 4 + m) * 2 + bj) * 512 + tix] = pack8(v); })
+            EPI_LOOP({ const float rs = ssq ? 1.0f / sqrtf(ssq[row] * (1.0f / 1024.0f) + 1e-6f) : 1.0f;
+                       _Pragma("unroll") for (int j = 0; j < 8; ++j) v[j] = sigmoidf_(v[j] * rs); scr[((ai * 4 + m) * 2 + bj) * 512 + tix] = pack8(v); })
         } else {
 #pragma unroll
             for (int aq = 0; aq < 4; ++aq) {
@@ -241,9 +244,11 @@
     }
 };
 struct EpiRes {
-    const float* base; float* out;
+    const float* base; float* out; bf16_t* xg; const float* g; float* ssq;
     __device__ __forceinline__ void operator()(const f32x4 (&acc)[2][2][4][2], const GUnit& u, int wr, int wc, int fr, int fq) const {
         asm volatile("" : "+v"(fr), "+v"(fq));
+        float gq[2][8], sqv[8];
+        if (xg) { ld8f(g + u.pn * 256 + wc * 32 + 8 * fq, gq[0]); ld8f(g + u.pn * 256 + 128 + wc * 32 + 8 * fq, gq[1]); }
 #pragma unroll
         for (int aq = 0; aq < 4; ++aq) {
             const int ai = aq >> 1, m0 = (aq & 1) * 2;
@@ -256,17 +261,38 @@
                     b0[m][bj] = *(const f32x4*)(base + off); b1[m][bj] = *(const f32x4*)(base + off + 4);
                 }
 #pragma unroll
-            for (int m = m0; m < m0 + 2; ++m)
+            for (int m = m0; m < m0 + 2; ++m) {
+                float sq = 0.f;
 #pragma unroll
                 for (int bj = 0; bj < 2; ++bj) {
-                    const size_t off = (size_t)(u.pm * 256 + ai * 128 + wr * 64 + m * 16 + fr) * 1024 + u.pn * 256 + bj * 128 + wc * 32 + 8 * fq;
-                    *(f32x4*)(out + off) = b0[m][bj] + acc[ai][bj][m][0]; *(f32x4*)(out + off + 4) = b1[m][bj] + acc[ai][bj][m][1];
+                    const int row = u.pm * 256 + ai * 128 + wr * 64 + m * 16 + fr;
+                    const size_t off = (size_t)row * 1024 + u.pn * 256 + bj * 128 + wc * 32 + 8 * fq;
+                    const f32x4 o0 = b0[m][bj] + acc[ai][bj][m][0], o1 = b1[m][bj] + acc[ai][bj][m][1];
+                    *(f32x4*)(out + off) = o0; *(f32x4*)(out + off + 4) = o1;
+                    if (xg) {
+                        sq += (o0[0] * o0[0] + o0[1] * o0[1]) + (o0[2] * o0[2] + o0[3] * o0[3]) + (o1[0] * o1[0] + o1[1] * o1[1]) + (o1[2] * o1[2] + o1[3] * o1[3]);
+                        float xv[8] = {o0[0] * gq[bj][0], o0[1] * gq[bj][1], o0[2] * gq[bj][2], o0[3] * gq[bj][3], o1[0] * gq[bj][4], o1[1] * gq[bj][5], o1[2] * gq[bj][6], o1[3] * gq[bj][7]};
+                        *(u32x4*)(xg + off) = pack8(xv);
+                    }
                 }
+                sqv[ai * 4 + m] = sq;
+            }
+        }
+        if (xg) {
+#pragma unroll
+            for (int q = 0; q < 8; ++q) { sqv[q] += __shfl_xor(sqv[q], 16); sqv[q] += __shfl_xor(sqv[q], 32); }
+            if (fq == 0) {
+#pragma unroll
+                for (int q = 0; q < 8; ++q) {
+                    __attribute__((address_space(1))) float* ap = (__attribute__((address_space(1))) float*)(ssq + (u.pm * 256 + (q >> 2) * 128 + wr * 64 + (q & 3) * 16 + fr));
+                    (void)__hip_atomic_fetch_add(ap, sqv[q], __ATOMIC_RELAXED, __HIP_MEMORY_SCOPE_AGENT);
+                }
+            }
         }
     }
 };
 struct EpiGU {
-    bf16_t* act;
+    bf16_t* act; const float* ssq;
     __device__ __forceinline__ void operator()(const f32x4 (&acc)[2][2][4][2], const GUnit& u, int wr, int wc, int fr, int fq) const {
         asm volatile("" : "+v"(fr), "+v"(fq));
 #pragma unroll
@@ -274,7 +300,8 @@
 #pragma unroll
             for (int m = 0; m < 4; ++m) {
                 const int row = u.pm * 256 + ai * 128 + wr * 64 + m * 16 + fr; const int col = u.pn * 128 + wc * 32 + 8 * fq;
-                const f32x4 g0 = acc[ai][0][m][0], g1 = acc[ai][0][m][1], u0 = acc[ai][1][m][0], u1 = acc[ai][1][m][1];
+                const float rs = 1.0f / sqrtf(ssq[row] * (1.0f / 1024.0f) + 1e-6f);
+                const f32x4 g0 = acc[ai][0][m][0] * rs, g1 = acc[ai][0][m][1] * rs, u0 = acc[ai][1][m][0] * rs, u1 = acc[ai][1][m][1] * rs;
                 float v[8];
 #pragma unroll
                 for (int j = 0; j < 4; ++j) { v[j] = g0[j] * sigmoidf_(g0[j]) * u0[j]; v[4 + j] = g1[j] * sigmoidf_(g1[j]) * u1[j]; }
@@ -328,6 +355,7 @@
         transpose_item(src, N, kb * 64, n0, dst, drow0, ldd, dk0, scr, lane);
     }
     const int gt = bid_() * NTHR + tid, NGT = G * NTHR;
+    for (int idx = gt; idx < 3 * MTOK; idx += NGT) ((float*)(KWS + WS_SSQ))[idx] = 0.f;
     for (int idx = gt; idx < NL * 1536 * 32; idx += NGT) {
         const int l = idx / (1536 * 32), r = idx % (1536 * 32), row = r >> 5, kc = (r & 31) * 8;
         const bool diag = row < 512 ? (kc < 64) : row < 1024 ? (kc >= 64 && kc < 128) : (kc >= 128);
@@ -371,7 +399,8 @@
     }
 }
 
-__device__ __forceinline__ u32x4 qk_prep(const u32x4 raw, const float* g, const _Float16* rp, int c, float scale) {
+typedef _Float16 h16x8 __attribute__((ext_vector_type(8)));
+__device__ __forceinline__ u32x4 qk_prep(const u32x4 raw, const float* g, const u32x4 cs8, const u32x4 sn8, int c, float scale) {
     float x[8]; unpack8(raw, x);
     float ss = 0.f;
 #pragma unroll
@@ -379,13 +408,13 @@
     ss = dpp_sum8(ss);
     const float rstd = 1.0f / sqrtf(ss * (1.0f / 64.0f) + 1e-6f);
     float gg[8]; ld8f(g + c * 8, gg);
-    const int ci = (c & 3) * 8;
+    const h16x8 ch = __builtin_bit_cast(h16x8, cs8), sh = __builtin_bit_cast(h16x8, sn8);
     float o[8];
 #pragma unroll
     for (int j = 0; j < 8; ++j) {
         const float y = x[j] * rstd * gg[j];
         const float pr = __shfl_xor(y, 4);
-        const float cs = (float)rp[ci + j], sn = (float)rp[32 + ci + j];
+        const float cs = (float)ch[j], sn = (float)sh[j];
         o[j] = (c < 4 ? y * cs - pr * sn : y * cs + pr * sn) * scale;
     }
     return pack8(o);
@@ -403,23 +432,40 @@
     LAS bf16_t* Vt = (LAS bf16_t*)(lds + 36864);
     LAS bf16_t* Qs = (LAS bf16_t*)(lds + 70656);
     const int c = tid & 7;
+    const int ci = (c & 3) * 8;
+    {
+        u32x4 kraw[4], vraw[4], kcs[4], ksn[4];
+#pragma unroll
+        for (int pass = 0; pass < 4; ++pass) {
+            const int row = pass * 64 + (tid >> 3); const int tokk = tok0 - 128 + row; const bool valid = (nbk > 0) || (row >= 128);
+            const int tk = valid ? tokk : tok0;
+            kraw[pass] = ld16(PATT + (size_t)tk * 768 + 512 + kvh * 64 + c * 8); vraw[pass] = ld16(PATT + (size_t)tk * 768 + 640 + kvh * 64 + c * 8);
+            kcs[pass] = *(const u32x4*)(rope + (size_t)tk * 64 + ci); ksn[pass] = *(const u32x4*)(rope + (size_t)tk * 64 + 32 + ci);
+            if (!valid) { kraw[pass] = (u32x4){0u, 0u, 0u, 0u}; vraw[pass] = kraw[pass]; }
+        }
+#pragma unroll
+        for (int pass = 0; pass < 4; ++pass) {
+            const int row = pass * 64 + (tid >> 3);
+            *(LAS u32x4*)(Ks + row * 72 + c * 8) = qk_prep(kraw[pass], kg, kcs[pass], ksn[pass], c, 1.0f);
+            LAS bf16_t* vp = Vt + (c * 8) * 264 + row; const u32x4 vr = vraw[pass];
+            vp[0 * 264] = (bf16_t)(vr.x & 0xffffu); vp[1 * 264] = (bf16_t)(vr.x >> 16); vp[2 * 264] = (bf16_t)(vr.y & 0xffffu); vp[3 * 264] = (bf16_t)(vr.y >> 16);
+            vp[4 * 264] = (bf16_t)(vr.z & 0xffffu); vp[5 * 264] = (bf16_t)(vr.z >> 16); vp[6 * 264] = (bf16_t)(vr.w & 0xffffu); vp[7 * 264] = (bf16_t)(vr.w >> 16);
+        }
+    }
 #pragma unroll 1
-    for (int pass = 0; pass < 4; ++pass) {
-        const int row = pass * 64 + (tid >> 3); const int tokk = tok0 - 128 + row; const bool valid = (nbk > 0) || (row >= 128);
-        u32x4 kraw = (u32x4){0u, 0u, 0u, 0u}, vraw = kraw;
-        const int tk = valid ? tokk : tok0;
-        if (valid) { kraw = ld16(PATT + (size_t)tokk * 768 + 512 + kvh * 64 + c * 8); vraw = ld16(PATT + (size_t)tokk * 768 + 640 + kvh * 64 + c * 8); }
-        const u32x4 kp = qk_prep(kraw, kg, rope + (size_t)tk * 64, c, 1.0f);
-        *(LAS u32x4*)(Ks + row * 72 + c * 8) = kp;
-        LAS bf16_t* vp = Vt + (c * 8) * 264 + row;
-        vp[0 * 264] = (bf16_t)(vraw.x & 0xffffu); vp[1 * 264] = (bf16_t)(vraw.x >> 16); vp[2 * 264] = (bf16_t)(vraw.y & 0xffffu); vp[3 * 264] = (bf16_t)(vraw.y >> 16);
-        vp[4 * 264] = (bf16_t)(vraw.z & 0xffffu); vp[5 * 264] = (bf16_t)(vraw.z >> 16); vp[6 * 264] = (bf16_t)(vraw.w & 0xffffu); vp[7 * 264] = (bf16_t)(vraw.w >> 16);
-    }
-#pragma unroll 1
-    for (int pass = 0; pass < 8; ++pass) {
-        const int row = pass * 64 + (tid >> 3); const int g = row >> 7, ql = row & 127; const int tokq = tok0 + ql; const int hq = kvh * 4 + g;
-        const u32x4 qraw = ld16(PATT + (size_t)tokq * 768 + hq * 64 + c * 8);
-        *(LAS u32x4*)(Qs + row * 72 + c * 8) = qk_prep(qraw, qg, rope + (size_t)tokq * 64, c, 0.125f);
+    for (int ph2 = 0; ph2 < 2; ++ph2) {
+        u32x4 qraw[4], qcs[4], qsn[4];
+#pragma unroll
+        for (int i = 0; i < 4; ++i) {
+            const int row = (ph2 * 4 + i) * 64 + (tid >> 3); const int g = row >> 7, ql = row & 127; const int tokq = tok0 + ql; const int hq = kvh * 4 + g;
+            qraw[i] = ld16(PATT + (size_t)tokq * 768 + hq * 64 + c * 8);
+            qcs[i] = *(const u32x4*)(rope + (size_t)tokq * 64 + ci); qsn[i] = *(const u32x4*)(rope + (size_t)tokq * 64 + 32 + ci);
+        }
+#pragma unroll
+        for (int i = 0; i < 4; ++i) {
+            const int row = (ph2 * 4 + i) * 64 + (tid >> 3);
+            *(LAS u32x4*)(Qs + row * 72 + c * 8) = qk_prep(qraw[i], qg, qcs[i], qsn[i], c, 0.125f);
+        }
     }
     __syncthreads();
     const int g = wave >> 1; const int hq = kvh * 4 + g;
@@ -502,47 +548,77 @@
     const bf16_t* PRW = (const bf16_t*)(KWS + WS_PRW); const bf16_t* PPOOL = (const bf16_t*)(KWS + WS_PPOOL); const bf16_t* PCONV = (const bf16_t*)(KWS + WS_PCONV);
     bf16_t* M3 = (bf16_t*)(KWS + WS_M3); bf16_t* AL = (bf16_t*)(KWS + WS_ALORA);
     const float* mu = (const float*)karg(4) + l * RWC;
-    for (int idx = gt; idx < MTOK * 32; idx += NGT) {
-        const int m = idx >> 5, c8 = (idx & 31) * 8, t = m & (SEQ - 1);
-        float cur[8], prv[8], mm[8], o[8];
-        unpack8(ld16(PRW + (size_t)m * RWC + 1536 + c8), cur);
-        if (t > 0) unpack8(ld16(PRW + (size_t)(m - 1) * RWC + 1536 + c8), prv); else { _Pragma("unroll") for (int j = 0; j < 8; ++j) prv[j] = 0.f; }
+    for (int idx = gt; idx < (MTOK / 32) * 32; idx += NGT) {
+        const int run = idx >> 5, c8 = (idx & 31) * 8, m0 = run * 32, t0 = m0 & (SEQ - 1);
+        float mm[8], prv[8];
         ld8f(mu + 1536 + c8, mm);
-#pragma unroll
-        for (int j = 0; j < 8; ++j) { const float s = cur[j] + (prv[j] - cur[j]) * mm[j];
-            o[j] = c8 < 64 ? (1.0f - 2.0f / (__expf(2.0f * s) + 1.0f)) : (c8 < 128 ? s : sigmoidf_(s)); }
-        *(u32x4*)(AL + (size_t)m * 256 + c8) = pack8(o);
+        if (t0 > 0) unpack8(ld16(PRW + (size_t)(m0 - 1) * RWC + 1536 + c8), prv); else { _Pragma("unroll") for (int j = 0; j < 8; ++j) prv[j] = 0.f; }
+#pragma unroll 1
+        for (int tb = 0; tb < 32; tb += 8) {
+            u32x4 raw[8];
+#pragma unroll
+            for (int i = 0; i < 8; ++i) raw[i] = ld16(PRW + (size_t)(m0 + tb + i) * RWC + 1536 + c8);
+#pragma unroll
+            for (int i = 0; i < 8; ++i) {
+                float cur[8], o[8]; unpack8(raw[i], cur);
+#pragma unroll
+                for (int j = 0; j < 8; ++j) { const float sft = cur[j] + (prv[j] - cur[j]) * mm[j];
+                    o[j] = c8 < 64 ? (1.0f - 2.0f / (__expf(2.0f * sft) + 1.0f)) : (c8 < 128 ? sft : sigmoidf_(sft)); prv[j] = cur[j]; }
+                *(u32x4*)(AL + (size_t)(m0 + tb + i) * 256 + c8) = pack8(o);
+            }
+        }
     }
     const float* cw = (const float*)karg(19) + l * 3 * 512;
-    for (int idx = gt; idx < MTOK * 64; idx += NGT) {
-        const int m = idx >> 6, c8 = (idx & 63) * 8, t = m & (SEQ - 1);
-        float bg[8], a[8] = {0.f, 0.f, 0.f, 0.f, 0.f, 0.f, 0.f, 0.f};
-        unpack8(ld16(PCONV + (size_t)m * 1536 + c8), bg);
-#pragma unroll
-        for (int k = 0; k < 3; ++k) {
-            if (t - 2 + k >= 0) { float cc[8], uu[8], ww[8];
-                unpack8(ld16(PCONV + (size_t)(m - 2 + k) * 1536 + 512 + c8), cc); unpack8(ld16(PCONV + (size_t)(m - 2 + k) * 1536 + 1024 + c8), uu); ld8f(cw + k * 512 + c8, ww);
-#pragma unroll
-                for (int j = 0; j < 8; ++j) a[j] += ww[j] * (cc[j] * uu[j]); }
-        }
-#pragma unroll
-        for (int j = 0; j < 8; ++j) a[j] *= bg[j];
-        *(u32x4*)(M3 + (size_t)m * 1536 + 512 + c8) = pack8(a);
-    }
-    for (int idx = gt; idx < MTOK * 64; idx += NGT) {
-        const int m = idx >> 6, c8 = (idx & 63) * 8, t = m & (SEQ - 1);
+    for (int idx = gt; idx < (MTOK / 32) * 64; idx += NGT) {
+        const int run = idx >> 6, c8 = (idx & 63) * 8, m0 = run * 32, t0 = m0 & (SEQ - 1);
+        float w0[8], w1[8], w2[8], p2[8], p1[8];
+        ld8f(cw + c8, w0); ld8f(cw + 512 + c8, w1); ld8f(cw + 1024 + c8, w2);
+        if (t0 > 0) { float a[8], bq[8]; unpack8(ld16(PCONV + (size_t)(m0 - 2) * 1536 + 512 + c8), a); unpack8(ld16(PCONV + (size_t)(m0 - 2) * 1536 + 1024 + c8), bq);
+#pragma unroll
+            for (int j = 0; j < 8; ++j) p2[j] = a[j] * bq[j];
+            unpack8(ld16(PCONV + (size_t)(m0 - 1) * 1536 + 512 + c8), a); unpack8(ld16(PCONV + (size_t)(m0 - 1) * 1536 + 1024 + c8), bq);
+#pragma unroll
+            for (int j = 0; j < 8; ++j) p1[j] = a[j] * bq[j]; }
+        else { _Pragma("unroll") for (int j = 0; j < 8; ++j) { p2[j] = 0.f; p1[j] = 0.f; } }
+#pragma unroll 1
+        for (int tb = 0; tb < 32; tb += 4) {
+            u32x4 rb[4], rc[4], ru[4];
+#pragma unroll
+            for (int i = 0; i < 4; ++i) { const bf16_t* q = PCONV + (size_t)(m0 + tb + i) * 1536 + c8; rb[i] = ld16(q); rc[i] = ld16(q + 512); ru[i] = ld16(q + 1024); }
+#pragma unroll
+            for (int i = 0; i < 4; ++i) {
+                float bg[8], cc[8], uu[8], o[8]; unpack8(rb[i], bg); unpack8(rc[i], cc); unpack8(ru[i], uu);
+#pragma unroll
+                for (int j = 0; j < 8; ++j) { const float p0 = cc[j] * uu[j]; o[j] = bg[j] * (w0[j] * p2[j] + w1[j] * p1[j] + w2[j] * p0); p2[j] = p1[j]; p1[j] = p0; }
+                *(u32x4*)(M3 + (size_t)(m0 + tb + i) * 1536 + 512 + c8) = pack8(o);
+            }
+        }
+    }
+    for (int idx = gt; idx < (MTOK / 32) * 64; idx += NGT) {
+        const int run = idx >> 6, c8 = (idx & 63) * 8, m0 = run * 32, t0 = m0 & (SEQ - 1);
         const int win = 2 << (c8 >> 7);
-        float u0[8], s[8];
-        unpack8(ld16(PPOOL + (size_t)m * 512 + c8), u0);
-#pragma unroll
-        for (int j = 0; j < 8; ++j) s[j] = u0[j];
-        for (int d = 1; d < win; ++d) { if (t - d >= 0) { float uu[8]; unpack8(ld16(PPOOL + (size_t)(m - d) * 512 + c8), uu);
-#pragma unroll
-                for (int j = 0; j < 8; ++j) s[j] += uu[j]; } }
-        const float ic = 1.0f / (float)(t + 1 < win ? t + 1 : win);
-#pragma unroll
-        for (int j = 0; j < 8; ++j) s[j] = s[j] * ic - u0[j];
-        *(u32x4*)(M3 + (size_t)m * 1536 + c8) = pack8(s);
+        float sw[8];
+#pragma unroll
+        for (int j = 0; j < 8; ++j) sw[j] = 0.f;
+        if (t0 > 0) { for (int d = 1; d < win; ++d) { float uu[8]; unpack8(ld16(PPOOL + (size_t)(m0 - d) * 512 + c8), uu);
+#pragma unroll
+                for (int j = 0; j < 8; ++j) sw[j] += uu[j]; } }
+#pragma unroll 1
+        for (int tb = 0; tb < 32; tb += 8) {
+            u32x4 rn[8], ro[8];
+#pragma unroll
+            for (int i = 0; i < 8; ++i) { const int m = m0 + tb + i; rn[i] = ld16(PPOOL + (size_t)m * 512 + c8);
+                const bool has = (t0 + tb + i - win + 1) >= 0;
+                ro[i] = has ? ld16(PPOOL + (size_t)(m - win + 1) * 512 + c8) : (u32x4){0u, 0u, 0u, 0u}; }
+#pragma unroll
+            for (int i = 0; i < 8; ++i) {
+                float un[8], uo[8], o[8]; unpack8(rn[i], un); unpack8(ro[i], uo);
+                const int t = t0 + tb + i; const float ic = 1.0f / (float)(t + 1 < win ? t + 1 : win);
+#pragma unroll
+                for (int j = 0; j < 8; ++j) { const float full = sw[j] + un[j]; o[j] = full * ic - un[j]; sw[j] = full - uo[j]; }
+                *(u32x4*)(M3 + (size_t)(m0 + tb + i) * 1536 + c8) = pack8(o);
+            }
+        }
     }
 }
 
@@ -839,11 +915,11 @@
     if (RUN(0) && RUN(1)) { grid.sync(); if (tid_(wv) == 0) (void)xb_add(&xbar.bar[XB_XCNT(xbar.x)], 1u); }
 #pragma unroll 1
     for (int l = 0; l < NL; ++l) {
-        const int pb = 1 + 11 * l;
+        const int pb = 1 + 9 * l;
         const char* wl = (const char*)(KWS + WS_W) + (size_t)l * LW_ELEMS * 2;
         if (RUN(pb + 0)) REP(0) {
             pg::DenseSched S{(const char*)(KWS + WS_H), wl + OW_IN * 2, 2048u, 2048u, 16, 256, 18, G, bid_()};
-            pg::EpiIn E{(bf16_t*)(KWS + WS_PRW), (bf16_t*)(KWS + WS_PPOOL), (bf16_t*)(KWS + WS_PCONV), (bf16_t*)(KWS + WS_PATT)};
+            pg::EpiIn E{(bf16_t*)(KWS + WS_PRW), (bf16_t*)(KWS + WS_PPOOL), (bf16_t*)(KWS + WS_PCONV), (bf16_t*)(KWS + WS_PATT), l == 0 ? (const float*)nullptr : (const float*)(KWS + WS_SSQ) + 1 * MTOK};
             pg::gemm_phase(lds, S, E, wv);
         }
         SYNC(pb + 0);
@@ -862,38 +938,34 @@
         if (RUN(pb + 5)) REP(5) {
             const int c = bid_();
             pg::BRSched S{(const char*)(KWS + WS_H), wl + OW_IN * 2, (const char*)(KWS + WS_MA), (const char*)(KWS + WS_M3), wl + OW_BR * 2, G, c};
-            pg::EpiBR E{(u32x4*)(KWS + WS_GSCR + (size_t)c * 131072), (bf16_t*)(KWS + WS_MIXED)};
+            pg::EpiBR E{(u32x4*)(KWS + WS_GSCR + (size_t)c * 131072), (bf16_t*)(KWS + WS_MIXED), l == 0 ? (const float*)nullptr : (const float*)(KWS + WS_SSQ) + 1 * MTOK};
             pg::gemm_phase(lds, S, E, wv);
         }
         SYNC(pb + 5);
         if (RUN(pb + 6)) {
             pg::DenseSched S{(const char*)(KWS + WS_MIXED), wl + OW_O * 2, 2048u, 2048u, 16, 256, 4, G, bid_()};
-            pg::EpiRes E{l == 0 ? (const float*)karg(0) : (const float*)KOUT, KOUT};
+            pg::EpiRes E{l == 0 ? (const float*)karg(0) : (const float*)KOUT, KOUT, (bf16_t*)(KWS + WS_H), (const float*)karg(26) + l * DM, (float*)(KWS + WS_SSQ) + (l == 0 ? 0 : 2) * MTOK};
             pg::gemm_phase(lds, S, E, wv);
         }
         SYNC(pb + 6);
-        if (RUN(pb + 7)) REP(7) norm_phase(KOUT, (const float*)karg(26) + l * DM, (bf16_t*)(KWS + WS_H), wv);
+        if (RUN(pb + 7)) REP(8) {
+            pg::DenseSched S{(const char*)(KWS + WS_H), wl + OW_GU * 2, 2048u, 2048u, 16, 256, 22, G, bid_()};
+            pg::EpiGU E{(bf16_t*)(KWS + WS_ACT), (const float*)(KWS + WS_SSQ) + (l == 0 ? 0 : 2) * MTOK};
+            pg::gemm_phase(lds, S, E, wv);
+        }
         SYNC(pb + 7);
-        if (RUN(pb + 8)) REP(8) {
-            pg::DenseSched S{(const char*)(KWS + WS_H), wl + OW_GU * 2, 2048u, 2048u, 16, 256, 22, G, bid_()};
-            pg::EpiGU E{(bf16_t*)(KWS + WS_ACT)};
+        if (RUN(pb + 8)) {
+            pg::DenseSched S{(const char*)(KWS + WS_ACT), wl + OW_D * 2, (unsigned)(DFF * 2), (unsigned)(DFF * 2), 44, 256, 4, G, bid_()};
+            pg::EpiRes E{(const float*)KOUT, KOUT, l + 1 < NL ? (bf16_t*)(KWS + WS_H) : (bf16_t*)nullptr, (const float*)karg(2) + (l + 1 < NL ? l + 1 : 0) * DM, (float*)(KWS + WS_SSQ) + 1 * MTOK};
             pg::gemm_phase(lds, S, E, wv);
         }
         SYNC(pb + 8);
-        if (RUN(pb + 9)) {
-            pg::DenseSched S{(const char*)(KWS + WS_ACT), wl + OW_D * 2, (unsigned)(DFF * 2), (unsigned)(DFF * 2), 44, 256, 4, G, bid_()};
-            pg::EpiRes E{(const float*)KOUT, KOUT};
-            pg::gemm_phase(lds, S, E, wv);
-        }
-        SYNC(pb + 9);
-        if (RUN(pb + 10) && l + 1 < NL) norm_phase(KOUT, (const float*)karg(2) + (l + 1) * DM, (bf16_t*)(KWS + WS_H), wv);
-        SYNC(pb + 10);
     }
 #undef RUN
 #undef SYNC
 }
 
-constexpr int N_PHASES = 1 + 11 * NL - 1;
+constexpr int N_PHASES = 1 + 9 * NL;
 
 extern "C" void kernel_launch(void* const* d_in, const int* in_sizes, int n_in, void* d_out, int out_size, void* d_ws, size_t ws_size, hipStream_t stream) {
     static int grid = 0;
```

Result: faster. 8.568 ms (-2.8%).
